# Optimization experiments

Measured on AMD Instinct MI355X. Metric: run time of the kernel, lower is better.

Reference implementation:

```python
"""Hybrid diffusion / flow-matching trunk: DEPTH layers, context-prefix serving step.

Every layer uses the same weights for context and latent tokens:
  adaLN: (shift1, scale1, gate1, shift2, scale2, gate2) = SiLU(cond) @ w_ada[l] + b_ada[l]
         (cond = c_ctx for context tokens, c for latent tokens).
  sub-layer 1: RMSNorm -> modulate -> one combined input projection whose columns feed
    A  chunked spatial-gating MLP (8 groups x 128 ch, 128-position chunks, bidirectional),
    B  softmax attention, 8 heads x 128: latent queries use a 2-D neighbourhood window
       (min(8,ROWS) x 16, clamped, over the GRID_W=64 grid) with a learned 2-D relative
       bias and 2-D axial rotary, plus ALL context keys in one softmax; context queries
       attend to all context keys (no position),
    C  bidirectional HGRN2 (8 heads, key dim 128, value dim 128), chunkwise scans; latent
       scans start from the cached final context state of the same direction,
    and three per-channel sigmoid branch gates. Each branch is lifted to D_MODEL, gated,
    summed and sent through one output projection; post-RMSNorm; gated residual.
  sub-layer 2: RMSNorm -> modulate -> SwiGLU FFN -> post-RMSNorm -> gated residual.

Inputs: x_prompt (BATCH, SEQ, D), x_sample (DEC_BATCH, DEC_SEQ, D),
  cache_attn_k, cache_attn_v (DEC_BATCH, DEPTH, PAST_LEN, 8, 128),
  state_hgrn (DEC_BATCH, DEPTH, 2, 8, 128, 128)  [axis 2: forward, backward],
  c (DEC_BATCH, D), c_ctx (D,), then the weights.
Returns (y_prompt, y_sample, new_attn_k, new_attn_v, new_state_hgrn):
  y_prompt (BATCH, SEQ, D), y_sample (DEC_BATCH, DEC_SEQ, D),
  new_attn_k, new_attn_v (BATCH, DEPTH, SEQ, 8, 128),
  new_state_hgrn (BATCH, DEPTH, 2, 8, 128, 128).
"""
import jax, jax.numpy as jnp
from jax import lax

D_MODEL = 2048
BATCH = 32
SEQ = 256
DEPTH = 4
DEC_BATCH = 2
DEC_SEQ = 1024
PAST_LEN = 512

GRID_W = 64
A_GROUPS = 8
A_GROUP_DIM = 128
A_WIDTH = A_GROUPS * A_GROUP_DIM
A_CHUNK = 128
B_HEADS = 8
B_HEAD_DIM = 128
B_WIDTH = B_HEADS * B_HEAD_DIM
NB_ROWS_MAX = 8
NB_COLS = 16
ROPE_THETA = 10000.0
CTX_Q_BLOCK = 128
C_HEADS = 8
C_KEY_DIM = 128
C_VAL_DIM = 128
C_FWIDTH = C_HEADS * C_KEY_DIM
C_VWIDTH = C_HEADS * C_VAL_DIM
C_CHUNK = 32
D_FF = -(-8 * D_MODEL // (3 * 256)) * 256
NORM_EPS = 1e-6
NEG_INF = -1e30
IN_SIZES = (A_WIDTH, A_WIDTH, B_WIDTH, B_WIDTH, B_WIDTH, C_FWIDTH, C_FWIDTH, C_FWIDTH,
            C_VWIDTH, C_VWIDTH, D_MODEL, D_MODEL, D_MODEL)
IN_WIDTH = sum(IN_SIZES)


def rmsnorm(x, g=None):
    xf = x.astype(jnp.float32)
    y = xf * lax.rsqrt(jnp.mean(xf * xf, -1, keepdims=True) + NORM_EPS)
    if g is not None:
        y = y * g.astype(jnp.float32)
    return y.astype(x.dtype)


def layernorm_plain(x):
    xf = x.astype(jnp.float32)
    mu = jnp.mean(xf, -1, keepdims=True)
    var = jnp.mean(jnp.square(xf - mu), -1, keepdims=True)
    return ((xf - mu) * lax.rsqrt(var + NORM_EPS)).astype(x.dtype)


def split_cols(z):
    out, start = [], 0
    for size in IN_SIZES:
        out.append(z[..., start:start + size])
        start += size
    return out


def ada_mod(cond, w_ada_l, b_ada_l):
    m = jax.nn.silu(cond) @ w_ada_l + b_ada_l
    return jnp.split(m[:, None, :], 6, axis=-1)


def axial_rope(x):
    n, hd = x.shape[1], x.shape[-1]
    ax = hd // 2
    pos = jnp.arange(n)
    inv = ROPE_THETA ** (-jnp.arange(0, ax, 2, dtype=jnp.float32) / ax)

    def rot(xa, p):
        ang = p.astype(jnp.float32)[:, None] * inv[None, :]
        ang = jnp.concatenate([ang, ang], -1)[None, :, None, :]
        x1, x2 = jnp.split(xa, 2, axis=-1)
        return xa * jnp.cos(ang) + jnp.concatenate([-x2, x1], -1) * jnp.sin(ang)

    xf = x.astype(jnp.float32)
    out = jnp.concatenate([rot(xf[..., :ax], pos // GRID_W), rot(xf[..., ax:], pos % GRID_W)], -1)
    return out.astype(x.dtype)


def chunk_mlp(u, v, w_s, b_s):
    bsz, n, _ = u.shape
    u = jax.nn.gelu(u)
    v = layernorm_plain(jax.nn.gelu(v))
    vr = v.reshape(bsz, n // A_CHUNK, A_CHUNK, A_GROUPS, A_GROUP_DIM)
    z = jnp.einsum('gts,bnsgc->bntgc', w_s, vr) + b_s.T[:, :, None]
    return u * z.reshape(bsz, n, A_WIDTH)


def ctx_attention(q, k, v):
    bsz, n, h, hd = q.shape
    scale = hd ** -0.5
    qb = q.reshape(bsz, n // CTX_Q_BLOCK, CTX_Q_BLOCK, h, hd).swapaxes(0, 1)

    def block(q_blk):
        s = jnp.einsum('bqhd,blhd->bhql', q_blk, k).astype(jnp.float32) * scale
        p = jax.nn.softmax(s, axis=-1).astype(v.dtype)
        return jnp.einsum('bhql,blhd->bqhd', p, v)

    return lax.map(block, qb).swapaxes(0, 1).reshape(bsz, n, h, hd)


def nbhd_attention(q, k, v, k_ctx, v_ctx, rpb):
    bsz, n, h, hd = q.shape
    rows = n // GRID_W
    wr = min(NB_ROWS_MAX, rows)
    scale = hd ** -0.5
    grid = lambda t: t.reshape(bsz, rows, GRID_W, h, hd)
    qg, kg, vg = grid(q), grid(k), grid(v)
    cols = jnp.arange(GRID_W)
    c_start = jnp.clip(cols - NB_COLS // 2, 0, GRID_W - NB_COLS)
    col_ok = (cols[None, :] >= c_start[:, None]) & (cols[None, :] < c_start[:, None] + NB_COLS)
    dc_idx = jnp.clip(cols[None, :] - cols[:, None] + NB_COLS - 1, 0, 2 * NB_COLS - 2)
    rpb_cols = rpb[:, :, dc_idx]
    n_loc = wr * GRID_W

    def row_block(r):
        r_start = jnp.clip(r - wr // 2, 0, rows - wr)
        q_r = lax.dynamic_index_in_dim(qg, r, axis=1, keepdims=False)
        k_r = lax.dynamic_slice_in_dim(kg, r_start, wr, axis=1)
        v_r = lax.dynamic_slice_in_dim(vg, r_start, wr, axis=1)
        dr_idx = r_start + jnp.arange(wr) - r + NB_ROWS_MAX - 1
        bias = jnp.take(rpb_cols, dr_idx, axis=1).transpose(0, 2, 1, 3).astype(jnp.float32)
        s_loc = jnp.einsum('bqhd,bjkhd->bhqjk', q_r, k_r).astype(jnp.float32) * scale + bias[None]
        s_loc = jnp.where(col_ok[:, None, :], s_loc, NEG_INF)
        s_ctx = jnp.einsum('bqhd,blhd->bhql', q_r, k_ctx).astype(jnp.float32) * scale
        s = jnp.concatenate([s_loc.reshape(bsz, h, GRID_W, n_loc), s_ctx], -1)
        p = jax.nn.softmax(s, axis=-1).astype(v.dtype)
        p_loc = p[..., :n_loc].reshape(bsz, h, GRID_W, wr, GRID_W)
        return (jnp.einsum('bhqjk,bjkhd->bqhd', p_loc, v_r)
                + jnp.einsum('bhql,blhd->bqhd', p[..., n_loc:], v_ctx))

    o = lax.map(row_block, jnp.arange(rows))
    return o.swapaxes(0, 1).reshape(bsz, n, h, hd)


def hgrn_lower_bounds(lb_logits):
    p = jax.nn.softmax(lb_logits.astype(jnp.float32), axis=1)
    cs = jnp.cumsum(p, axis=1)
    return cs - cs[:, :1]


def hgrn_gates(z, lb):
    zf = z.astype(jnp.float32)
    log_f = jnp.logaddexp(jnp.log(lb), jnp.log1p(-lb) + jax.nn.log_sigmoid(zf))
    k = (1.0 - lb) * jax.nn.sigmoid(-zf)
    return log_f, k


def hgrn_scan(q, k, v, log_f, s0):
    bsz, n, h, _ = q.shape
    dv = v.shape[-1]
    nch = n // C_CHUNK

    def chunks(t):
        return t.astype(jnp.float32).reshape(bsz, nch, C_CHUNK, h, t.shape[-1]).swapaxes(0, 1)

    causal = jnp.tril(jnp.ones((C_CHUNK, C_CHUNK), dtype=bool))[None, :, :, None, None]

    def step(state, xs):
        qc, kc, vc, lf = xs
        b = jnp.cumsum(lf, axis=1)
        o_inter = jnp.einsum('bthd,bhde->bthe', qc * jnp.exp(b), state)
        decay = jnp.exp(jnp.where(causal, b[:, :, None] - b[:, None, :], -jnp.inf))
        attn = jnp.einsum('bthd,bshd,btshd->bhts', qc, kc, decay)
        o_intra = jnp.einsum('bhts,bshe->bthe', attn, vc)
        b_last = b[:, -1]
        state = (jnp.exp(b_last)[..., None] * state
                 + jnp.einsum('bshd,bshe->bhde', kc * jnp.exp(b_last[:, None] - b), vc))
        return state, o_inter + o_intra

    s_fin, o = lax.scan(step, s0.astype(jnp.float32), (chunks(q), chunks(k), chunks(v), chunks(log_f)))
    return o.swapaxes(0, 1).reshape(bsz, n, h, dv), s_fin


def hgrn_bidir(q, k_f, k_b, log_f_f, log_f_b, v, s0_f, s0_b):
    o_f, s_f = hgrn_scan(q, k_f, v, log_f_f, s0_f)
    rev = lambda t: jnp.flip(t, axis=1)
    o_b, s_b = hgrn_scan(rev(q), rev(k_b), rev(v), rev(log_f_b), s0_b)
    return o_f + rev(o_b), s_f, s_b


def swiglu(h, w_i, w_o):
    up, gate = jnp.split(h @ w_i, 2, axis=-1)
    return (jax.nn.silu(gate) * up) @ w_o


def trunk_layer(x, cond, p, lb, l, ctx):
    bsz, n, _ = x.shape
    sh1, sc1, g1, sh2, sc2, g2 = ada_mod(cond, p['w_ada'][l], p['b_ada'][l])
    gains = p['norm_g'][l]
    h = rmsnorm(x, gains[0]) * (1.0 + sc1) + sh1
    (a_u, a_v, b_q, b_k, b_v, c_q, c_ff, c_fb, c_i, c_g,
     gt_a, gt_b, gt_c) = split_cols(h @ p['w_in'][l])
    y_a = chunk_mlp(a_u, a_v, p['a_w'][l], p['a_b'][l])
    heads = lambda t: t.reshape(bsz, n, B_HEADS, B_HEAD_DIM)
    q, k, v = heads(b_q), heads(b_k), heads(b_v)
    if ctx is None:
        o_b = ctx_attention(q, k, v)
        s0_f = jnp.zeros((bsz, C_HEADS, C_KEY_DIM, C_VAL_DIM), jnp.float32)
        s0_b = s0_f
    else:
        k_ctx, v_ctx, s0_f, s0_b = ctx
        o_b = nbhd_attention(axial_rope(q), axial_rope(k), v, k_ctx, v_ctx, p['rpb'][l])
    y_b = o_b.reshape(bsz, n, B_WIDTH)
    chead = lambda t, d: t.reshape(bsz, n, C_HEADS, d)
    log_f_f, k_f = hgrn_gates(c_ff, lb[0, l])
    log_f_b, k_b = hgrn_gates(c_fb, lb[1, l])
    o_c, s_f, s_b = hgrn_bidir(chead(jax.nn.silu(c_q), C_KEY_DIM), chead(k_f, C_KEY_DIM), chead(k_b, C_KEY_DIM),
                               chead(log_f_f, C_KEY_DIM), chead(log_f_b, C_KEY_DIM), chead(c_i, C_VAL_DIM),
                               s0_f, s0_b)
    y_c = rmsnorm(o_c).reshape(bsz, n, C_VWIDTH).astype(x.dtype) * jax.nn.silu(c_g)
    merged = (jax.nn.sigmoid(gt_a) * (y_a @ p['w_up_a'][l])
              + jax.nn.sigmoid(gt_b) * (y_b @ p['w_up_b'][l])
              + jax.nn.sigmoid(gt_c) * (y_c @ p['w_up_c'][l]))
    x = x + g1 * rmsnorm(merged @ p['w_out'][l], gains[1])
    h2 = rmsnorm(x, gains[2]) * (1.0 + sc2) + sh2
    x = x + g2 * rmsnorm(swiglu(h2, p['w_ffn_in'][l], p['w_ffn_out'][l]), gains[3])
    if ctx is None:
        return x, (k, v, jnp.stack([s_f, s_b], axis=1))
    return x, None


def setup_inputs(seed: int = 0) -> dict:
    key = jax.random.key(seed)
    ks = jax.random.split(key, 22)
    nrm = lambda kk, shape, s: jax.random.normal(kk, shape, jnp.float32) * s
    return {
        'x_prompt': nrm(ks[0], (BATCH, SEQ, D_MODEL), 1.0),
        'x_sample': nrm(ks[1], (DEC_BATCH, DEC_SEQ, D_MODEL), 1.0),
        'cache_attn_k': nrm(ks[2], (DEC_BATCH, DEPTH, PAST_LEN, B_HEADS, B_HEAD_DIM), 1.0),
        'cache_attn_v': nrm(ks[3], (DEC_BATCH, DEPTH, PAST_LEN, B_HEADS, B_HEAD_DIM), 1.0),
        'state_hgrn': nrm(ks[4], (DEC_BATCH, DEPTH, 2, C_HEADS, C_KEY_DIM, C_VAL_DIM), 0.3),
        'c': nrm(ks[5], (DEC_BATCH, D_MODEL), 1.0),
        'c_ctx': nrm(ks[6], (D_MODEL,), 1.0),
        'w_ada': nrm(ks[7], (DEPTH, D_MODEL, 6 * D_MODEL), 0.5 * D_MODEL ** -0.5),
        'b_ada': nrm(ks[8], (DEPTH, 6 * D_MODEL), 0.02),
        'norm_g': 1.0 + nrm(ks[9], (DEPTH, 4, D_MODEL), 0.02),
        'w_in': nrm(ks[10], (DEPTH, D_MODEL, IN_WIDTH), D_MODEL ** -0.5),
        'a_spatial_w': nrm(ks[11], (DEPTH, A_GROUPS, A_CHUNK, A_CHUNK), A_CHUNK ** -0.5),
        'a_spatial_b': 1.0 + nrm(ks[12], (DEPTH, A_GROUPS, A_CHUNK), 0.1),
        'nb_rpb': nrm(ks[13], (DEPTH, B_HEADS, 2 * NB_ROWS_MAX - 1, 2 * NB_COLS - 1), 0.5),
        'hgrn_lb_logits': nrm(ks[14], (2, DEPTH, C_FWIDTH), 0.5),
        'w_up_a': nrm(ks[15], (DEPTH, A_WIDTH, D_MODEL), A_WIDTH ** -0.5),
        'w_up_b': nrm(ks[16], (DEPTH, B_WIDTH, D_MODEL), B_WIDTH ** -0.5),
        'w_up_c': nrm(ks[17], (DEPTH, C_VWIDTH, D_MODEL), C_VWIDTH ** -0.5),
        'w_out': nrm(ks[18], (DEPTH, D_MODEL, D_MODEL), D_MODEL ** -0.5),
        'w_ffn_in': nrm(ks[19], (DEPTH, D_MODEL, 2 * D_FF), D_MODEL ** -0.5),
        'w_ffn_out': nrm(ks[20], (DEPTH, D_FF, D_MODEL), D_FF ** -0.5),
    }


def reference(x_prompt, x_sample, cache_attn_k, cache_attn_v, state_hgrn, c, c_ctx,
              w_ada, b_ada, norm_g, w_in, a_spatial_w, a_spatial_b, nb_rpb, hgrn_lb_logits,
              w_up_a, w_up_b, w_up_c, w_out, w_ffn_in, w_ffn_out):
    p = {'w_ada': w_ada, 'b_ada': b_ada, 'norm_g': norm_g, 'w_in': w_in,
         'a_w': a_spatial_w, 'a_b': a_spatial_b, 'rpb': nb_rpb,
         'w_up_a': w_up_a, 'w_up_b': w_up_b, 'w_up_c': w_up_c, 'w_out': w_out,
         'w_ffn_in': w_ffn_in, 'w_ffn_out': w_ffn_out}
    lb = hgrn_lower_bounds(hgrn_lb_logits)

    y_prompt = x_prompt
    ks_, vs_, ss_ = [], [], []
    for l in range(DEPTH):
        y_prompt, (k_l, v_l, s_l) = trunk_layer(y_prompt, c_ctx[None, :], p, lb, l, None)
        ks_.append(k_l)
        vs_.append(v_l)
        ss_.append(s_l)
    new_attn_k = jnp.stack(ks_, axis=1)
    new_attn_v = jnp.stack(vs_, axis=1)
    new_state_hgrn = jnp.stack(ss_, axis=1)

    y_sample = x_sample
    for l in range(DEPTH):
        ctx = (cache_attn_k[:, l], cache_attn_v[:, l], state_hgrn[:, l, 0], state_hgrn[:, l, 1])
        y_sample, _ = trunk_layer(y_sample, c, p, lb, l, ctx)

    return (y_prompt, y_sample, new_attn_k, new_attn_v, new_state_hgrn)
```

## Files before the change

### kernel.hip

```cpp
#include <hip/hip_runtime.h>
#include <cstdio>
#include <cstdint>
namespace pg8 {
#define PG8_LAS __attribute__((address_space(3)))
typedef unsigned short bf16_t;
typedef short bf16x8 __attribute__((ext_vector_type(8)));
typedef float f32x4 __attribute__((ext_vector_type(4)));
typedef unsigned u32x4 __attribute__((ext_vector_type(4)));
constexpr int BM = 256, BK = 64, HALF = 128, HTB = HALF * BK * 2  , STAGE_BYTES = 8 * HTB, NXCD = 8, WGM = 8;

__host__ __device__ __forceinline__ int lds_byte(int r, int c) { const int st = (r >> 4) * 2 + (c >> 5), rr = r & 15, cc = c & 31, ob = rr * 64 + cc * 2; return st * 1024 + (ob ^ (((ob >> 9) & 1) << 5)); }
__host__ __device__ __forceinline__ void stage_rc(int b, int& R, int& C) { const int st = b / 1024, sb = b % 1024, swz = sb ^ (((sb >> 9) & 1) << 5); R = (st >> 1) * 16 + swz / 64; C = (st & 1) * 32 + (swz % 64) / 2; }
__host__ __device__ __forceinline__ int perm32(int rho) { const int n = rho >> 4, i = rho & 15; return 8 * (i >> 2) + 4 * n + (i & 3); }

struct Unit { int pm, pn, kq; };
struct SplitOrder {
    int G, c;
    __host__ __device__ void init(int G_, int c_) { G = G_; c = c_; }
    __host__ __device__ bool next(int i, Unit& u) const { const long L = (long)i * G + c; if (L >= 256) return false; const int t = (int)L >> 2; u.kq = (int)L & 3; u.pm = t & 7; u.pn = t >> 3; return true; }
    __device__ __forceinline__ void a_ready(const Unit&) const {}
    __device__ __forceinline__ void done(const Unit&) const {}
};
struct Gemm { const bf16_t* A; const bf16_t* Bt; int M, N, K, lda, ldb, koff; };

struct StaticOrder {
    int nM, nN, nwg, G, c;
    __host__ __device__ void init(int M, int N, int G_, int c_) { nM = M / BM; nN = N / BM; nwg = nM * nN; G = G_; c = c_; }
    __host__ __device__ bool next(int i, Unit& u) const {
        const long L = (long)i * G + c; if (L >= nwg) return false;
        int wgid = (int)L; { const int q = nwg / NXCD, r = nwg % NXCD, xcd = wgid % NXCD, off = wgid / NXCD; wgid = (xcd < r ? xcd * (q + 1) : r * (q + 1) + (xcd - r) * q) + off; }
        const int nig = WGM * nN, gid = wgid / nig, fm = gid * WGM, gsz = (nM - fm) < WGM ? (nM - fm) : WGM;
        u.pm = fm + ((wgid % nig) % gsz); u.pn = (wgid % nig) / gsz; u.kq = 0; return true;
    }
    __device__ __forceinline__ void a_ready(const Unit&) const {}
    __device__ __forceinline__ void done(const Unit&) const {}
};
template <class Epi, class Sched, bool ALIGN_EPI = false, bool SP2 = false>
__device__ __forceinline__ void gemm_phase(PG8_LAS unsigned char* lds, const Gemm g, const Sched& S, const Epi& E) {
    int tid_ = threadIdx.x; asm volatile("" : "+v"(tid_));
    const int tid = tid_, wid = __builtin_amdgcn_readfirstlane(tid >> 6), lane = tid & 63, wr = wid >> 2, wc = wid & 3, fr = lane & 15, fq = lane >> 4;
    const int K = g.K, nt = K / BK;
    unsigned voffA[2], voffB[2];
#pragma unroll
    for (int i = 0; i < 2; ++i) { int R, C; stage_rc(tid * 16 + i * 8192, R, C); const int Rb = Epi::PERM ? ((R & ~31) + perm32(R & 31)) : R;
        voffA[i] = (unsigned)(R * g.lda + C) * 2u; voffB[i] = (unsigned)(Rb * g.ldb + C) * 2u; }
    const size_t kstep = (size_t)(BK * 2);
    const size_t hstepA = (size_t)HALF * g.lda * 2, hstepB = (size_t)HALF * g.ldb * 2;
    const size_t tstepA = 2 * hstepA, tstepB = 2 * hstepB;
    const unsigned ldsw = (unsigned)wid * 1024u;
    const int aoff = lds_byte(wr * 64 + fr, fq * 8), boff = lds_byte(wc * 32 + fr, fq * 8);
#define PG8_SA(b, h) (((b) * 2 + (h)) * HTB)
#define PG8_SB(b, h) ((4 + (b) * 2 + (h)) * HTB)
#define PG8_STAGE(bufoff, gbase, voff) do { _Pragma("unroll") for (int _i = 0; _i < 2; ++_i) \
        __builtin_amdgcn_global_load_lds((const unsigned*)((const char*)(gbase) + (voff)[_i]), (PG8_LAS unsigned*)(lds + (bufoff) + ldsw + _i * 8192), 16, 0, 0); } while (0)
#define PG8_LDA(dst, b, h) do { _Pragma("unroll") for (int m = 0; m < 4; ++m) _Pragma("unroll") for (int k = 0; k < 2; ++k) dst[m][k] = *(const PG8_LAS bf16x8*)(lds + PG8_SA(b, h) + aoff + m * 2048 + k * 1024); } while (0)
#define PG8_LDB(dst, b, h) do { _Pragma("unroll") for (int n = 0; n < 2; ++n) _Pragma("unroll") for (int k = 0; k < 2; ++k) dst[n][k] = *(const PG8_LAS bf16x8*)(lds + PG8_SB(b, h) + boff + n * 2048 + k * 1024); } while (0)
#define PG8_MMA(ai, bj, At, Bt) do { __builtin_amdgcn_s_setprio(1); _Pragma("unroll") for (int m = 0; m < 4; ++m) _Pragma("unroll") for (int n = 0; n < 2; ++n) _Pragma("unroll") for (int k = 0; k < 2; ++k) \
        acc[ai][bj][m][n] = __builtin_amdgcn_mfma_f32_16x16x32_bf16(Bt[n][k], At[m][k], acc[ai][bj][m][n], 0, 0, 0); __builtin_amdgcn_s_setprio(0); } while (0)
#define PG8_WAIT_V(n) asm volatile("s_waitcnt vmcnt(" #n ")" ::: "memory")
#define PG8_WAIT_L(n) asm volatile("s_waitcnt lgkmcnt(" #n ")" ::: "memory")
#define PG8_BAR __builtin_amdgcn_s_barrier()
#define PG8_SCHED __builtin_amdgcn_sched_barrier(0)
    Unit cur, nxt; int ui = 0;
    if (!S.next(0, cur)) return;
    f32x4 acc[2][2][4][2];
#pragma unroll
    for (int a = 0; a < 2; ++a)
#pragma unroll
        for (int b = 0; b < 2; ++b)
#pragma unroll
            for (int m = 0; m < 4; ++m)
#pragma unroll
                for (int n = 0; n < 2; ++n) acc[a][b][m][n] = (f32x4){0.f, 0.f, 0.f, 0.f};
    bf16x8 At[4][2], B0[2][2], B1[2][2];
    const char* cA = (const char*)g.A + (size_t)cur.pm * tstepA + (size_t)cur.kq * g.koff; const char* cB = (const char*)g.Bt + (size_t)cur.pn * tstepB + (size_t)cur.kq * g.koff;
    S.a_ready(cur);
    if constexpr (SP2) {
        PG8_STAGE(PG8_SB(0, 0), cB, voffB); PG8_STAGE(PG8_SB(0, 1), cB + hstepB, voffB); PG8_STAGE(PG8_SA(0, 0), cA, voffA); PG8_STAGE(PG8_SA(0, 1), cA + hstepA, voffA);
        if (wr == 1) PG8_BAR;
        PG8_WAIT_V(2); PG8_BAR;
        PG8_STAGE(PG8_SB(1, 0), cB + kstep, voffB); PG8_STAGE(PG8_SA(1, 0), cA + kstep, voffA); PG8_STAGE(PG8_SB(1, 1), cB + hstepB + kstep, voffB);
        PG8_WAIT_V(6); PG8_BAR;
    } else {
        PG8_STAGE(PG8_SB(0, 0), cB, voffB); PG8_STAGE(PG8_SA(0, 0), cA, voffA); PG8_STAGE(PG8_SB(0, 1), cB + hstepB, voffB); PG8_STAGE(PG8_SA(0, 1), cA + hstepA, voffA);
        if (wr == 1) PG8_BAR;
        PG8_WAIT_V(4); PG8_BAR;
        PG8_STAGE(PG8_SB(1, 0), cB + kstep, voffB); PG8_STAGE(PG8_SA(1, 0), cA + kstep, voffA); PG8_STAGE(PG8_SB(1, 1), cB + hstepB + kstep, voffB);
        PG8_WAIT_V(6); PG8_BAR;
    }
    for (;;) {
        const bool has_next = S.next(ui + 1, nxt);
        const char* nA = has_next ? (const char*)g.A + (size_t)nxt.pm * tstepA + (size_t)nxt.kq * g.koff : cA; const char* nB = has_next ? (const char*)g.Bt + (size_t)nxt.pn * tstepB + (size_t)nxt.kq * g.koff : cB;
        for (int t = 0; t < nt; t += 2) {
            const bool last = (t == nt - 2);
            const char* a1 = cA + (size_t)(t + 1) * kstep;
            const char* a2 = last ? nA : cA + (size_t)(t + 2) * kstep; const char* b2 = last ? nB : cB + (size_t)(t + 2) * kstep;
            const char* a3 = a2 + kstep; const char* b3 = b2 + kstep;
            if (last && has_next) S.a_ready(nxt);
            if constexpr (Epi::HOOK) { if (t == Epi::H1 || t == Epi::H2) E.hook(acc, cur, t, wr, wc, fr, fq); }
            if constexpr (SP2) {
            PG8_LDB(B0, 0, 0); PG8_LDB(B1, 0, 1); PG8_SCHED; PG8_LDA(At, 0, 0); PG8_STAGE(PG8_SA(1, 1), a1 + hstepA, voffA);
            PG8_WAIT_V(8); PG8_WAIT_L(0); PG8_BAR; PG8_MMA(0, 0, At, B0); PG8_MMA(0, 1, At, B1); PG8_BAR; PG8_SCHED;
            PG8_LDA(At, 0, 1); PG8_STAGE(PG8_SB(0, 0), b2, voffB); PG8_STAGE(PG8_SB(0, 1), b2 + hstepB, voffB); PG8_STAGE(PG8_SA(0, 0), a2, voffA);
            PG8_WAIT_V(8); PG8_WAIT_L(0); PG8_BAR; PG8_MMA(1, 0, At, B0); PG8_MMA(1, 1, At, B1); PG8_BAR; PG8_SCHED;
            PG8_LDB(B0, 1, 0); PG8_LDB(B1, 1, 1); PG8_SCHED; PG8_LDA(At, 1, 0); PG8_STAGE(PG8_SA(0, 1), a2 + hstepA, voffA);
            PG8_WAIT_V(8); PG8_WAIT_L(0); PG8_BAR; PG8_MMA(0, 0, At, B0); PG8_MMA(0, 1, At, B1); PG8_BAR; PG8_SCHED;
            PG8_LDA(At, 1, 1); PG8_STAGE(PG8_SB(1, 0), b3, voffB); PG8_STAGE(PG8_SB(1, 1), b3 + hstepB, voffB); PG8_STAGE(PG8_SA(1, 0), a3, voffA);
            PG8_WAIT_V(8); PG8_WAIT_L(0); PG8_BAR; PG8_MMA(1, 0, At, B0); PG8_MMA(1, 1, At, B1); PG8_BAR; PG8_SCHED;
            } else {
            PG8_LDB(B0, 0, 0); PG8_SCHED; PG8_LDA(At, 0, 0); PG8_STAGE(PG8_SA(1, 1), a1 + hstepA, voffA);
            PG8_WAIT_L(8); PG8_BAR; PG8_WAIT_L(0); PG8_MMA(0, 0, At, B0); PG8_BAR; PG8_SCHED;
            PG8_LDB(B1, 0, 1); PG8_STAGE(PG8_SB(0, 0), b2, voffB);
            PG8_BAR; PG8_WAIT_L(0); PG8_MMA(0, 1, At, B1); PG8_BAR;
            PG8_LDA(At, 0, 1); PG8_STAGE(PG8_SA(0, 0), a2, voffA);
            PG8_BAR; PG8_WAIT_L(0); PG8_MMA(1, 0, At, B0); PG8_BAR; PG8_SCHED;
            PG8_STAGE(PG8_SB(0, 1), b2 + hstepB, voffB);
            PG8_WAIT_V(6); PG8_BAR; PG8_MMA(1, 1, At, B1); PG8_BAR;
            PG8_LDB(B0, 1, 0); PG8_SCHED; PG8_LDA(At, 1, 0); PG8_STAGE(PG8_SA(0, 1), a2 + hstepA, voffA);
            PG8_WAIT_L(8); PG8_BAR; PG8_WAIT_L(0); PG8_MMA(0, 0, At, B0); PG8_BAR; PG8_SCHED;
            PG8_LDB(B1, 1, 1); PG8_STAGE(PG8_SB(1, 0), b3, voffB);
            PG8_BAR; PG8_WAIT_L(0); PG8_MMA(0, 1, At, B1); PG8_BAR;
            PG8_LDA(At, 1, 1); PG8_STAGE(PG8_SA(1, 0), a3, voffA);
            PG8_BAR; PG8_WAIT_L(0); PG8_MMA(1, 0, At, B0); PG8_BAR; PG8_SCHED;
            PG8_STAGE(PG8_SB(1, 1), b3 + hstepB, voffB);
            PG8_WAIT_V(6); PG8_BAR; PG8_MMA(1, 1, At, B1); PG8_BAR;
            }
        }
        if constexpr (ALIGN_EPI) { if (wr == 0) PG8_BAR; }
        if constexpr (!Epi::AFTER_DRAIN) { E(acc, cur, wr, wc, fr, fq); S.done(cur); }
        if (!has_next) break;
#pragma unroll
        for (int a = 0; a < 2; ++a)
#pragma unroll
            for (int b = 0; b < 2; ++b)
#pragma unroll
                for (int m = 0; m < 4; ++m)
#pragma unroll
                    for (int n = 0; n < 2; ++n) acc[a][b][m][n] = (f32x4){0.f, 0.f, 0.f, 0.f};
        cur = nxt; cA = nA; cB = nB; ++ui;
        if constexpr (ALIGN_EPI) { if (wr == 1) PG8_BAR; }
    }
    PG8_WAIT_V(0);
    if constexpr (!ALIGN_EPI) { if (wr == 0) PG8_BAR; }
    PG8_BAR;
    if constexpr (Epi::AFTER_DRAIN) { E.fused(acc, cur, wr, wc, fr, fq, lds, wid, lane); S.done(cur); }
#undef PG8_SA
#undef PG8_SB
#undef PG8_STAGE
#undef PG8_LDA
#undef PG8_LDB
#undef PG8_MMA
#undef PG8_WAIT_V
#undef PG8_WAIT_L
#undef PG8_BAR
#undef PG8_SCHED
}
}

#define GAS __attribute__((address_space(1)))
#define LAS __attribute__((address_space(3)))
typedef unsigned short bf16;
typedef unsigned v4u __attribute__((ext_vector_type(4)));
typedef unsigned v2u __attribute__((ext_vector_type(2)));
typedef float f32x4 __attribute__((ext_vector_type(4)));

constexpr int DM = 2048, NCTX = 8192, NLAT = 2048, MTOK = 10240, DEPTH = 4;
constexpr int INW = 16384, DFF = 5632, NFI = 11264, YW = 3072;
constexpr float EPS = 1e-6f;
constexpr int NWAVES = 8, NTHR = 512;

constexpr size_t MiB = 1u << 20;
constexpr size_t WS_CTL = 0, CTL_ZERO_BYTES = 1 * MiB;
constexpr size_t WS_MOD = 1 * MiB;
constexpr size_t WS_LB = 2 * MiB;
constexpr size_t WS_ROPE = 2 * MiB + 65536;
constexpr size_t WS_WT = 4 * MiB;
constexpr size_t WL_ELEMS = 78643200;
constexpr size_t OFF_IN = 0, OFF_UP = 33554432, OFF_OUT = 39845888, OFF_FI = 44040192, OFF_FO = 67108864;
constexpr size_t WS_Z = 604 * MiB;
constexpr size_t WS_LOGF = 924 * MiB;
constexpr size_t WS_H = 1004 * MiB;
constexpr size_t WS_Y = 1044 * MiB;
constexpr size_t WS_OF = 1104 * MiB;
constexpr size_t WS_OB = 1144 * MiB;
constexpr size_t WS_TP = 1184 * MiB;
constexpr size_t TPQ = 2048 * 2048;
constexpr size_t WS_MG = 1264 * MiB;
constexpr size_t WS_T = 1304 * MiB;
constexpr size_t WS_ACT = 1384 * MiB;
constexpr size_t WS_END = 1494 * MiB;
constexpr int CW_BAR = 4096;
constexpr int CW_Q = 16384;
constexpr size_t OUT_Y = 0, OUT_K = 20971520, OUT_V = OUT_K + 33554432, OUT_S = OUT_V + 33554432, OUT_END = OUT_S + 33554432;

constexpr int LDS_BYTES = 155648;
constexpr int LDSCTL_OFF = 154624;

constexpr int PH_PRO = 0, PH_T1 = 1, PH_L0 = 2, PH_PER_LAYER = 9, PH_END = PH_L0 + DEPTH * PH_PER_LAYER;

struct Args {
    const float *x_prompt, *x_sample, *cache_k, *cache_v, *state, *c, *c_ctx, *w_ada, *b_ada, *norm_g, *w_in, *a_w, *a_b, *rpb, *lb_logits, *w_up_a, *w_up_b, *w_up_c, *w_out, *w_fi, *w_fo;
    float* out; unsigned char* ws; int ph_lo, ph_hi;
};

__device__ __forceinline__ float bf2f_lo(unsigned w) { return __uint_as_float(w << 16); }
__device__ __forceinline__ float bf2f_hi(unsigned w) { return __uint_as_float(w & 0xffff0000u); }
__device__ __forceinline__ unsigned f2bf(float f) { unsigned u = __float_as_uint(f); return (u + 0x7fffu + ((u >> 16) & 1u)) >> 16; }
typedef __bf16 bf16x2_t __attribute__((ext_vector_type(2)));
typedef float f32x2_t __attribute__((ext_vector_type(2)));
__device__ __forceinline__ unsigned cvtpk(float lo, float hi) { const f32x2_t v = {lo, hi}; return __builtin_bit_cast(unsigned, __builtin_convertvector(v, bf16x2_t)); }
__device__ __forceinline__ unsigned pk2(float lo, float hi) { return cvtpk(lo, hi); }
__device__ __forceinline__ void unpack8(const v4u w, float (&f)[8]) {
    f[0] = bf2f_lo(w.x); f[1] = bf2f_hi(w.x); f[2] = bf2f_lo(w.y); f[3] = bf2f_hi(w.y); f[4] = bf2f_lo(w.z); f[5] = bf2f_hi(w.z); f[6] = bf2f_lo(w.w); f[7] = bf2f_hi(w.w); }
__device__ __forceinline__ v4u pack8(const float (&f)[8]) { v4u w; w.x = pk2(f[0], f[1]); w.y = pk2(f[2], f[3]); w.z = pk2(f[4], f[5]); w.w = pk2(f[6], f[7]); return w; }
__device__ __forceinline__ float wave_sum(float v) {
#pragma unroll
    for (int o = 1; o < 64; o <<= 1) v += __shfl_xor(v, o);
    return v;
}
__device__ __forceinline__ float sigmoidf_(float x) { return __builtin_amdgcn_rcpf(1.0f + __builtin_amdgcn_exp2f(-1.4426950408889634f * x)); }
__device__ __forceinline__ float siluf_(float x) { return x * __builtin_amdgcn_rcpf(1.0f + __builtin_amdgcn_exp2f(-1.4426950408889634f * x)); }
__device__ __forceinline__ float gelu_tanh_(float x) { const float y = (-1.4426950408889634f * 1.5957691216057308f) * (x + 0.044715f * x * x * x); return x * __builtin_amdgcn_rcpf(1.0f + __builtin_amdgcn_exp2f(y)); }

#define XB_TMO      128
#define XB_XCNT(j)  (256  + 64 * (j))
#define XB_XSUB(j)  (1280 + 64 * (j))
#define XB_XGEN(j)  (2304 + 64 * (j))
#define XB_TOP      3328
#define XB_TOPGEN   3392
#define XCD_BAR_WORDS 3456
#define XB_SPIN_CAP (1u << 18)
__device__ __forceinline__ unsigned xb_ld(unsigned* p)              { return __hip_atomic_load(p, __ATOMIC_RELAXED, __HIP_MEMORY_SCOPE_AGENT); }
__device__ __forceinline__ unsigned xb_add(unsigned* p, unsigned v) { return __hip_atomic_fetch_add(p, v, __ATOMIC_RELAXED, __HIP_MEMORY_SCOPE_AGENT); }
__device__ __forceinline__ unsigned xb_xcc_id() { return (unsigned)__builtin_amdgcn_s_getreg((3 << 11) | 20) & 0xFu; }
#define XB_SPIN(cond, bar) do { unsigned _sp = 0; while (cond) { __builtin_amdgcn_s_sleep(1); \
    if ((++_sp & 255u) == 0u) { if (xb_ld(&(bar)[XB_TMO])) break; if (_sp > XB_SPIN_CAP) { atomicAdd(&(bar)[XB_TMO], 1u); break; } } } } while (0)
struct XcdBarrier { unsigned* bar; unsigned x; volatile LAS unsigned* st; };
__device__ __forceinline__ XcdBarrier xcd_barrier_post(unsigned* bar, volatile LAS unsigned* st) {
    XcdBarrier b; b.bar = bar; b.x = xb_xcc_id(); b.st = st;
    if (threadIdx.x == 0) (void)xb_add(&bar[XB_XCNT(b.x)], 1u);
    return b;
}
__device__ __forceinline__ void xcd_barrier_complete(unsigned* bar, unsigned x, unsigned& nloc, unsigned& nx) {
    const unsigned G = gridDim.x * gridDim.y * gridDim.z;
    unsigned sum, cnt, mine, sp = 0u;
    for (;;) {
        sum = 0u; cnt = 0u; mine = 0u;
#pragma unroll
        for (unsigned j = 0; j < 16; ++j) { const unsigned c = xb_ld(&bar[XB_XCNT(j)]); sum += c; cnt += (c > 0u) ? 1u : 0u; mine = (j == x) ? c : mine; }
        if (sum == G) break;
        __builtin_amdgcn_s_sleep(1);
        if ((++sp & 255u) == 0u) { if (xb_ld(&bar[XB_TMO])) break; if (sp > XB_SPIN_CAP) { atomicAdd(&bar[XB_TMO], 1u); break; } }
    }
    nloc = mine > 0u ? mine : 1u; nx = cnt > 0u ? cnt : 1u;
}
__device__ __forceinline__ void xcd_barrier(const XcdBarrier& b) {
    asm volatile("s_waitcnt vmcnt(0)" ::: "memory");
    __syncthreads();
    if (threadIdx.x == 0) {
        unsigned* bar = b.bar;
        __builtin_amdgcn_s_waitcnt(0);
        unsigned nloc = b.st[0], nx = b.st[1];
        if (nloc == 0u) { xcd_barrier_complete(bar, b.x, nloc, nx); b.st[0] = nloc; b.st[1] = nx; }
        const unsigned old = xb_add(&bar[XB_XSUB(b.x)], 1u);
        const unsigned gen = old / nloc;
        if (old + 1u == (gen + 1u) * nloc) {
            __builtin_amdgcn_fence(__ATOMIC_RELEASE, "agent");
            asm volatile("s_waitcnt vmcnt(0)" ::: "memory");
            const unsigned og = xb_add(&bar[XB_TOP], 1u);
            const unsigned tg = og / nx;
            if (og + 1u == (tg + 1u) * nx) xb_add(&bar[XB_TOPGEN], 1u);
            else XB_SPIN(xb_ld(&bar[XB_TOPGEN]) == tg, bar);
            __builtin_amdgcn_fence(__ATOMIC_ACQUIRE, "agent");
            xb_add(&bar[XB_XGEN(b.x)], 1u);
            asm volatile("s_waitcnt vmcnt(0)" ::: "memory");
        } else {
            XB_SPIN(xb_ld(&bar[XB_XGEN(b.x)]) == gen, bar);
            __builtin_amdgcn_fence(__ATOMIC_ACQUIRE, "agent");
            asm volatile("s_waitcnt vmcnt(0)" ::: "memory");
        }
    }
    __syncthreads();
}

struct EpiIn {
    static constexpr bool PERM = true, AFTER_DRAIN = false, HOOK = false; static constexpr int H1 = -1, H2 = -1, NST = 16;
    bf16* Z; float* LOGF; const float* lbp  ; float* outK; float* outV;
    template <int KIND>
    __device__ __forceinline__ void body(const f32x4 (&acc)[2][2][4][2], const pg8::Unit& u, int wr, int wc, int fr, int fq) const {
        const int row0 = u.pm * 256 + wr * 64 + fr, colt = u.pn * 256 + wc * 32 + 8 * fq;
        const int seg = u.pn >> 2;
#pragma unroll
        for (int ai = 0; ai < 2; ++ai)
#pragma unroll
            for (int m = 0; m < 4; ++m) {
                const int row = row0 + ai * 128 + m * 16;
                bf16* zrow = Z + (size_t)row * INW + colt;
#pragma unroll
                for (int bj = 0; bj < 2; ++bj) {
                    float v[8];
#pragma unroll
                    for (int j = 0; j < 4; ++j) { v[j] = acc[ai][bj][m][0][j]; v[4 + j] = acc[ai][bj][m][1][j]; }
                    if (KIND == 5) {
                        const int c2 = colt + bj * 128 - 6144;
                        const float* lb = lbp + (seg - 6) * 4096 + (c2 & 1023);
                        float o[8];
#pragma unroll
                        for (int j = 0; j < 8; ++j) { const float b = lb[j]; o[j] = 1.4426950408889634f * logf(b + (1.0f - b) * sigmoidf_(v[j])); }
                        float* dst = LOGF + (size_t)row * 2048 + c2;
                        *(f32x4*)dst = (f32x4){o[0], o[1], o[2], o[3]}; *(f32x4*)(dst + 4) = (f32x4){o[4], o[5], o[6], o[7]};
                    } else {
                        if (KIND == 4) {
                            if (row < NCTX) { float* dst = (seg == 3 ? outK : outV) + ((size_t)(row >> 8) * 1024 + (row & 255)) * 1024 + (colt + bj * 128 - (seg == 3 ? 3072 : 4096));
                                *(f32x4*)dst = (f32x4){v[0], v[1], v[2], v[3]}; *(f32x4*)(dst + 4) = (f32x4){v[4], v[5], v[6], v[7]}; }
                        }
                        if (KIND == 1) {
#pragma unroll
                            for (int j = 0; j < 8; ++j) v[j] = gelu_tanh_(v[j]);
                        }
                        if (KIND == 2) {
#pragma unroll
                            for (int j = 0; j < 8; ++j) v[j] = siluf_(v[j]);
                        }
                        if (KIND == 3) {
#pragma unroll
                            for (int j = 0; j < 8; ++j) v[j] = sigmoidf_(v[j]);
                        }
                        *(v4u*)(zrow + bj * 128) = pack8(v);
                    }
                }
                asm volatile("" ::: "memory");
            }
    }
    __device__ __forceinline__ void operator()(const f32x4 (&acc)[2][2][4][2], const pg8::Unit& u, int wr, int wc, int fr, int fq) const {
        const int seg = u.pn >> 2;
        if (seg >= 10) body<3>(acc, u, wr, wc, fr, fq);
        else if (seg == 0 || seg == 1) body<1>(acc, u, wr, wc, fr, fq);
        else if (seg == 5 || seg == 9) body<2>(acc, u, wr, wc, fr, fq);
        else if (seg == 3 || seg == 4) body<4>(acc, u, wr, wc, fr, fq);
        else if (seg == 6 || seg == 7) body<5>(acc, u, wr, wc, fr, fq);
        else body<0>(acc, u, wr, wc, fr, fq);
    }
};
struct EpiUpK {
    static constexpr bool PERM = true, AFTER_DRAIN = false, HOOK = true; static constexpr int H1 = 16, H2 = 32, NST = 16;
    const bf16* Zg  ; bf16* MG;
    __device__ __forceinline__ void hook(f32x4 (&acc)[2][2][4][2], const pg8::Unit& u, int t, int wr, int wc, int fr, int fq) const {
        int frl = fr, fql = fq; asm volatile("" : "+v"(frl), "+v"(fql));
        const int row0 = u.pm * 256 + wr * 64 + frl, colt = u.pn * 256 + wc * 32 + 8 * fql;
        const bf16* zn = Zg + (t == 16 ? 0 : 2048);
#pragma unroll
        for (int ai = 0; ai < 2; ++ai) {
            v4u nw[4][2], dw[4][2];
#pragma unroll
            for (int m = 0; m < 4; ++m)
#pragma unroll
                for (int bj = 0; bj < 2; ++bj) { const size_t ro = (size_t)(row0 + ai * 128 + m * 16) * INW + colt + bj * 128; nw[m][bj] = *(const v4u*)(zn + ro); dw[m][bj] = *(const v4u*)(zn + 2048 + ro); }
#pragma unroll
            for (int m = 0; m < 4; ++m)
#pragma unroll
                for (int bj = 0; bj < 2; ++bj) {
                    float gn[8], gd[8]; unpack8(nw[m][bj], gn); unpack8(dw[m][bj], gd);
#pragma unroll
                    for (int j = 0; j < 4; ++j) { acc[ai][bj][m][0][j] *= gn[j] * __builtin_amdgcn_rcpf(gd[j]); acc[ai][bj][m][1][j] *= gn[4 + j] * __builtin_amdgcn_rcpf(gd[4 + j]); }
                }
            asm volatile("" ::: "memory");
        }
    }
    __device__ __forceinline__ void operator()(const f32x4 (&acc)[2][2][4][2], const pg8::Unit& u, int wr, int wc, int fr, int fq) const {
        const int row0 = u.pm * 256 + wr * 64 + fr, colt = u.pn * 256 + wc * 32 + 8 * fq;
#pragma unroll
        for (int ai = 0; ai < 2; ++ai)
#pragma unroll
            for (int m = 0; m < 4; ++m) {
                const int row = row0 + ai * 128 + m * 16;
#pragma unroll
                for (int bj = 0; bj < 2; ++bj) {
                    const int col = colt + bj * 128;
                    float g[8]; unpack8(*(const v4u*)(Zg + 4096 + (size_t)row * INW + col), g);
                    float v[8];
#pragma unroll
                    for (int j = 0; j < 4; ++j) { v[j] = acc[ai][bj][m][0][j] * g[j]; v[4 + j] = acc[ai][bj][m][1][j] * g[4 + j]; }
                    *(v4u*)(MG + (size_t)row * DM + col) = pack8(v);
                }
                asm volatile("" ::: "memory");
            }
    }
};
struct EpiBf16P {
    static constexpr bool PERM = true, AFTER_DRAIN = false, HOOK = false; static constexpr int H1 = -1, H2 = -1, NST = 16;
    bf16* C; int ldc; size_t kq_stride;
    __device__ __forceinline__ void operator()(const f32x4 (&acc)[2][2][4][2], const pg8::Unit& u, int wr, int wc, int fr, int fq) const {
        const int row0 = u.pm * 256 + wr * 64 + fr, colt = u.pn * 256 + wc * 32 + 8 * fq;
#pragma unroll
        for (int ai = 0; ai < 2; ++ai)
#pragma unroll
            for (int m = 0; m < 4; ++m) {
                bf16* rp = C + (size_t)u.kq * kq_stride + (size_t)(row0 + ai * 128 + m * 16) * ldc + colt;
#pragma unroll
                for (int bj = 0; bj < 2; ++bj) { float v[8];
#pragma unroll
                    for (int j = 0; j < 4; ++j) { v[j] = acc[ai][bj][m][0][j]; v[4 + j] = acc[ai][bj][m][1][j]; }
                    *(v4u*)(rp + bj * 128) = pack8(v); }
            }
    }
};
struct EpiSwi {
    static constexpr bool PERM = true, AFTER_DRAIN = false, HOOK = false; static constexpr int H1 = -1, H2 = -1, NST = 16;
    bf16* ACT;
    __device__ __forceinline__ void operator()(const f32x4 (&acc)[2][2][4][2], const pg8::Unit& u, int wr, int wc, int fr, int fq) const {
        const int row0 = u.pm * 256 + wr * 64 + fr, colt = u.pn * 128 + wc * 32 + 8 * fq;
#pragma unroll
        for (int ai = 0; ai < 2; ++ai)
#pragma unroll
            for (int m = 0; m < 4; ++m) {
                float v[8];
#pragma unroll
                for (int j = 0; j < 4; ++j) { v[j] = siluf_(acc[ai][1][m][0][j]) * acc[ai][0][m][0][j]; v[4 + j] = siluf_(acc[ai][1][m][1][j]) * acc[ai][0][m][1][j]; }
                *(v4u*)(ACT + (size_t)(row0 + ai * 128 + m * 16) * DFF + colt) = pack8(v);
            }
    }
};

struct Ctx {
    LAS unsigned char* lds; int tid, lane, wave, vcu, G;
};

__device__ __forceinline__ void cvt_item(const float* W, int N, int k0, int n0, bf16* dst, int dld, int drow0, int dcol0, LAS float* scr, int lane) {
    const float* src = W + (size_t)(k0 + (lane >> 4)) * N + n0 + 4 * (lane & 15);
    f32x4 v[16];
#pragma unroll
    for (int i = 0; i < 16; ++i) v[i] = *(const f32x4*)(src + (size_t)(4 * i) * N);
#pragma unroll
    for (int i = 0; i < 16; ++i) { LAS float* s = scr + (4 * i + (lane >> 4)) * 65 + 4 * (lane & 15); s[0] = v[i].x; s[1] = v[i].y; s[2] = v[i].z; s[3] = v[i].w; }
    asm volatile("s_waitcnt lgkmcnt(0)" ::: "memory");
    const int c = lane & 7;
#pragma unroll
    for (int j = 0; j < 8; ++j) { const int n = (lane >> 3) + 8 * j; const LAS float* s = scr + (8 * c) * 65 + n;
        v4u o; o.x = pk2(s[0 * 65], s[1 * 65]); o.y = pk2(s[2 * 65], s[3 * 65]); o.z = pk2(s[4 * 65], s[5 * 65]); o.w = pk2(s[6 * 65], s[7 * 65]);
        *(v4u*)(dst + (size_t)(drow0 + n) * dld + dcol0 + 8 * c) = o; }
    asm volatile("s_waitcnt lgkmcnt(0)" ::: "memory");
}
constexpr int IT_IN = 32 * 256, IT_UP = 16 * 32, IT_OUT = 32 * 32, IT_FI = 32 * 176, IT_FO = 88 * 32, IT_LAYER = IT_IN + 3 * IT_UP + IT_OUT + IT_FI + IT_FO;
__device__ __forceinline__ void cvt_layer_item(const Args& a, int l, int r, LAS float* scr, int lane) {
    bf16* wl = (bf16*)(a.ws + WS_WT) + (size_t)l * WL_ELEMS;
    if (r < IT_IN) { const int kb = r / 256, nb = r % 256; cvt_item(a.w_in + (size_t)l * DM * INW, INW, 64 * kb, 64 * nb, wl + OFF_IN, DM, 64 * nb, 64 * kb, scr, lane); return; }
    r -= IT_IN;
    if (r < 3 * IT_UP) { const int br = r / IT_UP, q = r % IT_UP, kb = q / 32, nb = q % 32;
        const float* w = (br == 0 ? a.w_up_a : (br == 1 ? a.w_up_b : a.w_up_c)) + (size_t)l * 1024 * DM;
        cvt_item(w, DM, 64 * kb, 64 * nb, wl + OFF_UP, YW, 64 * nb, 1024 * br + 64 * kb, scr, lane); return; }
    r -= 3 * IT_UP;
    if (r < IT_OUT) { const int kb = r / 32, nb = r % 32; cvt_item(a.w_out + (size_t)l * DM * DM, DM, 64 * kb, 64 * nb, wl + OFF_OUT, DM, 64 * nb, 64 * kb, scr, lane); return; }
    r -= IT_OUT;
    if (r < IT_FI) { const int kb = r / 176, nb = r % 176; const int n0 = 64 * nb;
        const int drow = (n0 < DFF) ? (256 * (n0 / 128) + (n0 % 128)) : (256 * ((n0 - DFF) / 128) + 128 + ((n0 - DFF) % 128));
        cvt_item(a.w_fi + (size_t)l * DM * NFI, NFI, 64 * kb, n0, wl + OFF_FI, DM, drow, 64 * kb, scr, lane); return; }
    r -= IT_FI;
    { const int kb = r / 32, nb = r % 32; cvt_item(a.w_fo + (size_t)l * DFF * DM, DM, 64 * kb, 64 * nb, wl + OFF_FO, DFF, 64 * nb, 64 * kb, scr, lane); }
}
__device__ __forceinline__ void phase_prologue(const Args& a, const Ctx& F) {
    unsigned char* ws = a.ws;
    {
        LAS float* scr = (LAS float*)(F.lds + F.wave * 16640);
        const int gw = F.vcu * NWAVES + F.wave, NGW = F.G * NWAVES;
        for (int it = gw; it < IT_LAYER; it += NGW) cvt_layer_item(a, 0, it, scr, F.lane);
    }
    __syncthreads();
    {
        LAS float* sc = (LAS float*)F.lds;
        LAS float* red = (LAS float*)(F.lds + 24576);
        float* MOD = (float*)(ws + WS_MOD);
        for (int i = F.tid; i < 3 * DM; i += NTHR) { const int ci = i / DM, k = i % DM; const float x = (ci == 0) ? a.c_ctx[k] : a.c[(ci - 1) * DM + k]; sc[i] = x / (1.0f + expf(-x)); }
        __syncthreads();
        const int cx = F.tid & 31, kg = F.tid >> 5;
        for (int u = F.vcu; u < 4 * 96; u += F.G) {
            const int l = u / 96, cb = u % 96;
            const float* wp = a.w_ada + ((size_t)l * DM + 128 * kg) * 12288 + 128 * cb + 4 * cx;
            f32x4 a0 = {0.f, 0.f, 0.f, 0.f}, a1 = a0, a2 = a0;
#pragma unroll 8
            for (int k = 0; k < 128; ++k) { const f32x4 w = *(const f32x4*)(wp + (size_t)k * 12288);
                const float s0 = sc[128 * kg + k], s1 = sc[DM + 128 * kg + k], s2 = sc[2 * DM + 128 * kg + k];
                a0 += w * s0; a1 += w * s1; a2 += w * s2; }
#pragma unroll
            for (int j = 0; j < 4; ++j) { red[(kg * 3 + 0) * 128 + 4 * cx + j] = a0[j]; red[(kg * 3 + 1) * 128 + 4 * cx + j] = a1[j]; red[(kg * 3 + 2) * 128 + 4 * cx + j] = a2[j]; }
            __syncthreads();
            if (F.tid < 384) { const int ci = F.tid / 128, col = F.tid % 128; float s = 0.f;
#pragma unroll
                for (int g = 0; g < 16; ++g) s += red[(g * 3 + ci) * 128 + col];
                MOD[(size_t)(l * 3 + ci) * 12288 + 128 * cb + col] = s + a.b_ada[l * 12288 + 128 * cb + col]; }
            __syncthreads();
        }
    }
    {
        float* LB = (float*)(ws + WS_LB); float* ROPE = (float*)(ws + WS_ROPE);
        for (int i = F.vcu * NTHR + F.tid; i < 2048; i += F.G * NTHR) {
            const int dir = i / 1024, f = i % 1024;
            float x[4], mx = -3.0e38f;
#pragma unroll
            for (int l = 0; l < 4; ++l) { x[l] = a.lb_logits[(dir * 4 + l) * 1024 + f]; mx = fmaxf(mx, x[l]); }
            float e[4], s = 0.f;
#pragma unroll
            for (int l = 0; l < 4; ++l) { e[l] = expf(x[l] - mx); s += e[l]; }
            float cs = 0.f;
#pragma unroll
            for (int l = 0; l < 4; ++l) { if (l > 0) cs += e[l] / s; LB[(dir * 4 + l) * 1024 + f] = cs; }
            const int p = i / 32, fi = i % 32;
            const float inv = powf(10000.0f, -(float)(2 * fi) / 64.0f), ang = (float)p * inv;
            ROPE[2 * i] = cosf(ang); ROPE[2 * i + 1] = sinf(ang);
        }
    }
}

__device__ __forceinline__ void rownorm_phase(const Args& a, const Ctx& F, bool first, const bf16* T, const float* gate  , const float* gpost,
                                              bool write_h, const float* gn, const float* scv, const float* shv  ) {
    float* X = a.out + OUT_Y; bf16* H = (bf16*)(a.ws + WS_H); const bf16* TP = (const bf16*)(a.ws + WS_TP);
    LAS float* V1 = (LAS float*)F.lds; LAS float* V2 = V1 + 3 * DM; LAS float* V3 = V2 + 3 * DM;
    __syncthreads();
    for (int i = F.tid; i < 3 * DM; i += NTHR) { const int ci = i / DM, c = i % DM;
        if (T) V1[i] = gate[(size_t)ci * 12288 + c] * gpost[c];
        if (write_h) { V2[i] = gn[c] * (1.0f + scv[(size_t)ci * 12288 + c]); V3[i] = shv[(size_t)ci * 12288 + c]; } }
    __syncthreads();
    const int gw = F.vcu * NWAVES + F.wave, NGW = F.G * NWAVES;
    for (int m = gw; m < MTOK; m += NGW) {
        const int ci = (m < NCTX) ? 0 : 1 + ((m - NCTX) >> 10);
        const float* xr = first ? ((m < NCTX) ? a.x_prompt + (size_t)m * DM : a.x_sample + (size_t)(m - NCTX) * DM) : X + (size_t)m * DM;
        f32x4 x[8];
#pragma unroll
        for (int j = 0; j < 8; ++j) x[j] = *((const f32x4*)xr + F.lane + 64 * j);
        if (T) {
            f32x4 t[8]; float ss = 0.f;
#pragma unroll
            for (int j = 0; j < 8; ++j) {
                if (m < NCTX) { const v2u w = *((const v2u*)(T + (size_t)m * DM) + F.lane + 64 * j); t[j] = (f32x4){bf2f_lo(w.x), bf2f_hi(w.x), bf2f_lo(w.y), bf2f_hi(w.y)}; }
                else { const v2u* tp = (const v2u*)(TP + (size_t)(m - NCTX) * DM) + F.lane + 64 * j; const v2u w0 = tp[0], w1 = tp[TPQ / 4], w2 = tp[2 * (TPQ / 4)], w3 = tp[3 * (TPQ / 4)];
                    t[j] = (f32x4){(bf2f_lo(w0.x) + bf2f_lo(w1.x)) + (bf2f_lo(w2.x) + bf2f_lo(w3.x)), (bf2f_hi(w0.x) + bf2f_hi(w1.x)) + (bf2f_hi(w2.x) + bf2f_hi(w3.x)),
                                   (bf2f_lo(w0.y) + bf2f_lo(w1.y)) + (bf2f_lo(w2.y) + bf2f_lo(w3.y)), (bf2f_hi(w0.y) + bf2f_hi(w1.y)) + (bf2f_hi(w2.y) + bf2f_hi(w3.y))}; }
                ss += (t[j].x * t[j].x + t[j].y * t[j].y) + (t[j].z * t[j].z + t[j].w * t[j].w); }
            const float r = 1.0f / sqrtf(wave_sum(ss) * (1.0f / DM) + EPS);
#pragma unroll
            for (int j = 0; j < 8; ++j) { const f32x4 v1 = *((const LAS f32x4*)(V1 + ci * DM) + F.lane + 64 * j); x[j] += v1 * (t[j] * r); }
        }
        if (T || first) {
#pragma unroll
            for (int j = 0; j < 8; ++j) *((f32x4*)(X + (size_t)m * DM) + F.lane + 64 * j) = x[j];
        }
        if (write_h) {
            float ss = 0.f;
#pragma unroll
            for (int j = 0; j < 8; ++j) ss += (x[j].x * x[j].x + x[j].y * x[j].y) + (x[j].z * x[j].z + x[j].w * x[j].w);
            const float r = 1.0f / sqrtf(wave_sum(ss) * (1.0f / DM) + EPS);
#pragma unroll
            for (int j = 0; j < 8; ++j) { const f32x4 v2 = *((const LAS f32x4*)(V2 + ci * DM) + F.lane + 64 * j), v3 = *((const LAS f32x4*)(V3 + ci * DM) + F.lane + 64 * j);
                const f32x4 h = x[j] * r * v2 + v3;
                v2u w; w.x = pk2(h.x, h.y); w.y = pk2(h.z, h.w);
                *((v2u*)(H + (size_t)m * DM) + F.lane + 64 * j) = w; }
        }
    }
    __syncthreads();
}

__device__ __forceinline__ void phase_ycnorm(const Args& a, const Ctx& F) {
    const float* OFp = (const float*)(a.ws + WS_OF); const float* OBp = (const float*)(a.ws + WS_OB);
    const bf16* Z = (const bf16*)(a.ws + WS_Z); bf16* Y = (bf16*)(a.ws + WS_Y);
    const int gw = F.vcu * NWAVES + F.wave, NGW = F.G * NWAVES;
    for (int m = gw; m < MTOK; m += NGW) {
        float o[16]; float ss = 0.f;
#pragma unroll
        for (int j = 0; j < 4; ++j) { const f32x4 p = *((const f32x4*)(OFp + (size_t)m * 1024 + 16 * F.lane) + j), q = *((const f32x4*)(OBp + (size_t)m * 1024 + 16 * F.lane) + j);
            const f32x4 s = p + q; o[4 * j] = s.x; o[4 * j + 1] = s.y; o[4 * j + 2] = s.z; o[4 * j + 3] = s.w; ss += (s.x * s.x + s.y * s.y) + (s.z * s.z + s.w * s.w); }
        ss += __shfl_xor(ss, 1); ss += __shfl_xor(ss, 2); ss += __shfl_xor(ss, 4);
        const float r = 1.0f / sqrtf(ss * (1.0f / 128.0f) + EPS);
        float g0[8], g1[8];
        unpack8(*(const v4u*)(Z + (size_t)m * INW + 9216 + 16 * F.lane), g0); unpack8(*(const v4u*)(Z + (size_t)m * INW + 9216 + 16 * F.lane + 8), g1);
        float y0[8], y1[8];
#pragma unroll
        for (int j = 0; j < 8; ++j) { y0[j] = o[j] * r * g0[j]; y1[j] = o[8 + j] * r * g1[j]; }
        *(v4u*)(Y + (size_t)m * YW + 2048 + 16 * F.lane) = pack8(y0); *(v4u*)(Y + (size_t)m * YW + 2048 + 16 * F.lane + 8) = pack8(y1);
    }
}

typedef short bf16x8 __attribute__((ext_vector_type(8)));
typedef short s16x4 __attribute__((ext_vector_type(4)));
typedef float f32x16 __attribute__((ext_vector_type(16)));
typedef __bf16 bf16x4_t __attribute__((ext_vector_type(4)));
#define MFMA32(a, b, c) __builtin_amdgcn_mfma_f32_32x32x16_bf16((a), (b), (c), 0, 0, 0)
__device__ __forceinline__ bf16x8 pack_regs(const f32x16& x, int s) {
    v4u p; p.x = cvtpk(x[8 * s], x[8 * s + 1]); p.y = cvtpk(x[8 * s + 2], x[8 * s + 3]); p.z = cvtpk(x[8 * s + 4], x[8 * s + 5]); p.w = cvtpk(x[8 * s + 6], x[8 * s + 7]);
    return __builtin_bit_cast(bf16x8, p);
}
__device__ __forceinline__ s16x4 tr_read(const LAS unsigned char* p) { return __builtin_bit_cast(s16x4, __builtin_amdgcn_ds_read_tr16_b64_v4bf16((LAS bf16x4_t*)p)); }
__device__ __forceinline__ bf16x8 tr_pair(const LAS unsigned char* lo, const LAS unsigned char* hi) { const s16x4 a = tr_read(lo), b = tr_read(hi); return __builtin_shufflevector(a, b, 0, 1, 2, 3, 4, 5, 6, 7); }
constexpr float ATT_SCALE = 0.08838834764831845f;
constexpr int KP = 272, VP = 320;
constexpr int ATT_K_OFF = 0, ATT_V_OFF = 256 * KP, ATT_RPB_OFF = ATT_V_OFF + 256 * VP;
struct AttnW { f32x16 O[4]; float m, l; };
template <int MODE, bool QLDS>
__device__ __forceinline__ void attn_tile(AttnW& W, const bf16x8 (&qf)[8], const LAS unsigned char* Ql, const LAS unsigned char* Kl, const LAS unsigned char* Vl, int kt0, int lane, const LAS float* rpb_row, int kc0, int qc) {
    const int r = lane & 31, h = lane >> 5;
    f32x16 sacc;
#pragma unroll
    for (int i = 0; i < 16; ++i) sacc[i] = 0.f;
    const LAS unsigned char* kp = Kl + (kt0 + r) * KP + 16 * h;
#pragma unroll
    for (int ks = 0; ks < 8; ++ks) { const bf16x8 a = *(const LAS bf16x8*)(kp + 32 * ks); const bf16x8 q = QLDS ? *(const LAS bf16x8*)(Ql + 32 * ks) : qf[ks]; sacc = MFMA32(a, q, sacc); }
    float mt = -1.0e30f;
    if (MODE == 1) {
        const int c_start = min(max(qc - 8, 0), 48);
        const int kb = kc0 + 4 * h - c_start;
        const LAS float* bp = rpb_row + (kc0 + 4 * h - qc + 15);
#pragma unroll
        for (int i = 0; i < 16; ++i) { const int off = (i & 3) + 8 * (i >> 2); const bool ok = (unsigned)(kb + off) < 16u;
            const float bias = bp[ok ? off : (qc - kc0 - 4 * h)];
            const float v = ok ? (sacc[i] * ATT_SCALE + bias) : -1.0e30f; sacc[i] = v; mt = fmaxf(mt, v); }
    } else {
#pragma unroll
        for (int i = 0; i < 16; ++i) { sacc[i] *= ATT_SCALE; mt = fmaxf(mt, sacc[i]); }
    }
    mt = fmaxf(mt, __shfl_xor(mt, 32));
    const float mn = fmaxf(W.m, mt), alpha = __expf(W.m - mn);
    float ls = 0.f;
#pragma unroll
    for (int i = 0; i < 16; ++i) { const float e = (MODE == 1 && sacc[i] < -1.0e29f) ? 0.f : __expf(sacc[i] - mn); sacc[i] = e; ls += e; }
    ls += __shfl_xor(ls, 32);
    W.l = W.l * alpha + ls; W.m = mn;
    if (__any(alpha != 1.0f)) {
#pragma unroll
        for (int dt = 0; dt < 4; ++dt)
#pragma unroll
            for (int i = 0; i < 16; ++i) W.O[dt][i] *= alpha;
    }
    const bf16x8 pb0 = pack_regs(sacc, 0), pb1 = pack_regs(sacc, 1);
    const int g = (lane >> 4) & 1, q4 = (lane & 15) >> 2, p4 = lane & 3;
    const LAS unsigned char* vp = Vl + (kt0 + 4 * h + q4) * VP + 32 * g + 8 * p4;
#pragma unroll
    for (int dt = 0; dt < 4; ++dt) {
        const bf16x8 v0 = tr_pair(vp + 64 * dt, vp + 64 * dt + 8 * VP);
        const bf16x8 v1 = tr_pair(vp + 64 * dt + 16 * VP, vp + 64 * dt + 24 * VP);
        W.O[dt] = MFMA32(v0, pb0, W.O[dt]); W.O[dt] = MFMA32(v1, pb1, W.O[dt]);
    }
}
__device__ __forceinline__ void attn_init(AttnW& W) {
    W.m = -1.0e30f; W.l = 0.f;
#pragma unroll
    for (int dt = 0; dt < 4; ++dt)
#pragma unroll
        for (int i = 0; i < 16; ++i) W.O[dt][i] = 0.f;
}
__device__ __forceinline__ void attn_store_dt(const f32x16& O, float inv, bf16* yrow, int dt, int h) {
#pragma unroll
    for (int g4 = 0; g4 < 4; ++g4) { v2u w; w.x = cvtpk(O[4 * g4] * inv, O[4 * g4 + 1] * inv); w.y = cvtpk(O[4 * g4 + 2] * inv, O[4 * g4 + 3] * inv);
        *(v2u*)(yrow + 32 * dt + 8 * g4 + 4 * h) = w; }
}

__device__ __forceinline__ void unitAttnCtx(const Args& a, const Ctx& F, int unit) {
    const int hd = unit & 7, b = unit >> 3;
    const bf16* Z = (const bf16*)(a.ws + WS_Z); bf16* Y = (bf16*)(a.ws + WS_Y);
    const LAS unsigned char* Kl = F.lds + ATT_K_OFF; const LAS unsigned char* Vl = F.lds + ATT_V_OFF;
    for (int p = F.tid; p < 4096; p += NTHR) { const int key = p >> 4, c16 = p & 15; const bf16* src = Z + (size_t)(b * 256 + key) * INW + hd * 128 + 8 * c16;
        *(LAS v4u*)(F.lds + ATT_K_OFF + key * KP + 16 * c16) = *(const v4u*)(src + 3072); *(LAS v4u*)(F.lds + ATT_V_OFF + key * VP + 16 * c16) = *(const v4u*)(src + 4096); }
    AttnW W; attn_init(W); bf16x8 qf[8];
    const int r = F.lane & 31, h = F.lane >> 5;
    const int mq = b * 256 + 32 * F.wave + r;
    { const bf16* qp = Z + (size_t)mq * INW + 2048 + hd * 128 + 8 * h;
#pragma unroll
      for (int ks = 0; ks < 8; ++ks) qf[ks] = __builtin_bit_cast(bf16x8, *(const v4u*)(qp + 16 * ks)); }
    __syncthreads();
#pragma unroll 1
    for (int kt = 0; kt < 8; ++kt) attn_tile<0, false>(W, qf, nullptr, Kl, Vl, 32 * kt, F.lane, nullptr, 0, 0);
    const float inv = 1.0f / W.l;
    bf16* yrow = Y + (size_t)mq * YW + 1024 + hd * 128;
#pragma unroll
    for (int dt = 0; dt < 4; ++dt) attn_store_dt(W.O[dt], inv, yrow, dt, h);
    __syncthreads();
}
constexpr int LQ_OFF = 0, LK_OFF = 64 * KP, LV_OFF = LK_OFF + 128 * KP, LRPB_OFF = LV_OFF + 128 * VP;
__device__ __forceinline__ void unitAttnLat(const Args& a, const Ctx& F, int l, int unit) {
    const int gr = unit & 15, hd = (unit >> 4) & 7, b = unit >> 7;
    const bf16* Z = (const bf16*)(a.ws + WS_Z); bf16* Y = (bf16*)(a.ws + WS_Y);
    const float* ROPE = (const float*)(a.ws + WS_ROPE);
    const LAS unsigned char* Kl = F.lds + LK_OFF; const LAS unsigned char* Vl = F.lds + LV_OFF; LAS float* rp = (LAS float*)(F.lds + LRPB_OFF);
    const int r = F.lane & 31, h = F.lane >> 5, qh = F.wave & 1, kt = F.wave >> 1;
    const int qc = 32 * qh + r;
    const int r_start = min(max(gr - 4, 0), 8);
    const int mq = NCTX + b * 1024 + gr * 64 + qc;
    __syncthreads();
    for (int i = F.tid; i < 15 * 31; i += NTHR) rp[i] = a.rpb[(size_t)(l * 8 + hd) * 465 + i];
    {
        const int qq = F.tid >> 3, half = (F.tid >> 2) & 1, sp = F.tid & 3, pos = half ? qq : gr;
        const bf16* src = Z + (size_t)(NCTX + b * 1024 + gr * 64 + qq) * INW + 2048 + hd * 128 + 64 * half + 8 * sp;
        const float* rt = ROPE + 2 * (pos * 32 + 8 * sp);
        float x[8], y[8], lo[8], hi[8]; unpack8(*(const v4u*)src, x); unpack8(*(const v4u*)(src + 32), y);
#pragma unroll
        for (int j4 = 0; j4 < 4; ++j4) { const f32x4 cssn = *(const f32x4*)(rt + 4 * j4);
            lo[2 * j4] = x[2 * j4] * cssn.x - y[2 * j4] * cssn.y; hi[2 * j4] = y[2 * j4] * cssn.x + x[2 * j4] * cssn.y;
            lo[2 * j4 + 1] = x[2 * j4 + 1] * cssn.z - y[2 * j4 + 1] * cssn.w; hi[2 * j4 + 1] = y[2 * j4 + 1] * cssn.z + x[2 * j4 + 1] * cssn.w; }
        LAS unsigned char* d = F.lds + LQ_OFF + qq * KP + 2 * (64 * half + 8 * sp);
        *(LAS v4u*)d = pack8(lo); *(LAS v4u*)(d + 64) = pack8(hi);
    }
    AttnW W; attn_init(W);
    const LAS unsigned char* Ql = F.lds + LQ_OFF + qc * KP + 16 * h;
    const bf16x8 qdummy[8] = {};
#pragma unroll 1
    for (int chn = 0; chn < 8; ++chn) {
        __syncthreads();
        if (chn < 4) {
#pragma unroll 1
            for (int job = F.tid; job < 1024; job += NTHR) {
                const int key = job >> 3, half = (job >> 2) & 1, sp = job & 3;
                const int kr = r_start + 2 * chn + (key >> 6), kc = key & 63, pos = half ? kc : kr;
                const bf16* src = Z + (size_t)(NCTX + b * 1024 + kr * 64 + kc) * INW + 3072 + hd * 128 + 64 * half + 8 * sp;
                const float* rt = ROPE + 2 * (pos * 32 + 8 * sp);
                float x[8], y[8], lo[8], hi[8]; unpack8(*(const v4u*)src, x); unpack8(*(const v4u*)(src + 32), y);
#pragma unroll
                for (int j4 = 0; j4 < 4; ++j4) { const f32x4 cssn = *(const f32x4*)(rt + 4 * j4);
                    lo[2 * j4] = x[2 * j4] * cssn.x - y[2 * j4] * cssn.y; hi[2 * j4] = y[2 * j4] * cssn.x + x[2 * j4] * cssn.y;
                    lo[2 * j4 + 1] = x[2 * j4 + 1] * cssn.z - y[2 * j4 + 1] * cssn.w; hi[2 * j4 + 1] = y[2 * j4 + 1] * cssn.z + x[2 * j4 + 1] * cssn.w; }
                LAS unsigned char* d = F.lds + LK_OFF + key * KP + 2 * (64 * half + 8 * sp);
                *(LAS v4u*)d = pack8(lo); *(LAS v4u*)(d + 64) = pack8(hi);
            }
#pragma unroll 2
            for (int p = F.tid; p < 2048; p += NTHR) { const int key = p >> 4, c16 = p & 15; const int kr = r_start + 2 * chn + (key >> 6), kc = key & 63;
                *(LAS v4u*)(F.lds + LV_OFF + key * VP + 16 * c16) = *(const v4u*)(Z + (size_t)(NCTX + b * 1024 + kr * 64 + kc) * INW + 4096 + hd * 128 + 8 * c16); }
        } else {
#pragma unroll 2
            for (int p = F.tid; p < 2048; p += NTHR) { const int key = p >> 4, c16 = p & 15;
                const size_t off = ((size_t)(b * 4 + l) * 512 + 128 * (chn - 4) + key) * 1024 + hd * 128 + 8 * c16;
                const f32x4 k0 = *(const f32x4*)(a.cache_k + off), k1 = *(const f32x4*)(a.cache_k + off + 4), v0 = *(const f32x4*)(a.cache_v + off), v1 = *(const f32x4*)(a.cache_v + off + 4);
                v4u kw, vw; kw.x = cvtpk(k0.x, k0.y); kw.y = cvtpk(k0.z, k0.w); kw.z = cvtpk(k1.x, k1.y); kw.w = cvtpk(k1.z, k1.w);
                vw.x = cvtpk(v0.x, v0.y); vw.y = cvtpk(v0.z, v0.w); vw.z = cvtpk(v1.x, v1.y); vw.w = cvtpk(v1.z, v1.w);
                *(LAS v4u*)(F.lds + LK_OFF + key * KP + 16 * c16) = kw; *(LAS v4u*)(F.lds + LV_OFF + key * VP + 16 * c16) = vw; }
        }
        __syncthreads();
        if (chn < 4) {
            const int kr = r_start + 2 * chn + (kt >> 1), dr = kr - gr + 7;
            attn_tile<1, true>(W, qdummy, Ql, Kl, Vl, 32 * kt, F.lane, rp + dr * 31, 32 * (kt & 1), qc);
        } else {
            attn_tile<0, true>(W, qdummy, Ql, Kl, Vl, 32 * kt, F.lane, nullptr, 0, 0);
        }
    }
    __syncthreads();
    LAS float* ML = (LAS float*)F.lds; LAS float* OB = (LAS float*)(F.lds + 4096);
    ML[(F.wave * 2 + 0) * 64 + F.lane] = W.m; ML[(F.wave * 2 + 1) * 64 + F.lane] = W.l;
#pragma unroll
    for (int dt = 0; dt < 4; ++dt)
#pragma unroll
        for (int i = 0; i < 16; ++i) OB[(F.wave * 64 + dt * 16 + i) * 64 + F.lane] = W.O[dt][i];
    __syncthreads();
    {
        float mi[4], li[4], mt = -1.0e30f;
#pragma unroll
        for (int k = 0; k < 4; ++k) { const int w2 = 2 * k + qh; mi[k] = ML[(w2 * 2 + 0) * 64 + F.lane]; li[k] = ML[(w2 * 2 + 1) * 64 + F.lane]; mt = fmaxf(mt, mi[k]); }
        float wk[4], lt = 0.f;
#pragma unroll
        for (int k = 0; k < 4; ++k) { wk[k] = __expf(mi[k] - mt); lt += wk[k] * li[k]; }
        const float inv = 1.0f / lt;
#pragma unroll
        for (int k = 0; k < 4; ++k) wk[k] *= inv;
        bf16* yrow = Y + (size_t)mq * YW + 1024 + hd * 128 + 32 * kt + 4 * h;
#pragma unroll
        for (int g4 = 0; g4 < 4; ++g4) {
            float o[4];
#pragma unroll
            for (int i = 0; i < 4; ++i) { float sacc = 0.f;
#pragma unroll
                for (int k = 0; k < 4; ++k) sacc += wk[k] * OB[((2 * k + qh) * 64 + kt * 16 + 4 * g4 + i) * 64 + F.lane];
                o[i] = sacc; }
            v2u w; w.x = cvtpk(o[0], o[1]); w.y = cvtpk(o[2], o[3]);
            *(v2u*)(yrow + 8 * g4) = w;
            asm volatile("" ::: "memory");
        }
    }
    __syncthreads();
}

constexpr int AW_OFF = 0, AV_OFF = 128 * KP, AST_OFF = AV_OFF + 128 * VP;
__device__ __forceinline__ void unitA(const Args& a, const Ctx& F, int l, int unit) {
    const int ch = unit >> 3, g = unit & 7, m0 = ch * 128;
    const bf16* Z = (const bf16*)(a.ws + WS_Z); bf16* Y = (bf16*)(a.ws + WS_Y);
    LAS float* st = (LAS float*)(F.lds + AST_OFF);
    __syncthreads();
#pragma unroll 4
    for (int i = 0; i < 16; ++i) {
        const int s = 16 * F.wave + i;
        const bf16* rp = Z + (size_t)(m0 + s) * INW + 1024 + 16 * F.lane;
        float x0[8], x1[8]; unpack8(*(const v4u*)rp, x0); unpack8(*(const v4u*)(rp + 8), x1);
        float sm = 0.f, sq = 0.f;
#pragma unroll
        for (int j = 0; j < 8; ++j) { sm += x0[j] + x1[j]; sq += x0[j] * x0[j] + x1[j] * x1[j]; }
        sm = wave_sum(sm); sq = wave_sum(sq);
        const float mean = sm * (1.0f / 1024.0f), var = fmaxf(sq * (1.0f / 1024.0f) - mean * mean, 0.f);
        if (F.lane == 0) { st[s] = mean; st[128 + s] = 1.0f / sqrtf(var + EPS); }
    }
    {
        const int t = F.tid >> 2, s0 = 32 * (F.tid & 3);
        const float* wp = a.a_w + ((size_t)(l * 8 + g) * 128 + t) * 128 + s0;
#pragma unroll
        for (int q = 0; q < 4; ++q) { const f32x4 w0 = *(const f32x4*)(wp + 8 * q), w1 = *(const f32x4*)(wp + 8 * q + 4);
            v4u o; o.x = cvtpk(w0.x, w0.y); o.y = cvtpk(w0.z, w0.w); o.z = cvtpk(w1.x, w1.y); o.w = cvtpk(w1.z, w1.w);
            *(LAS v4u*)(F.lds + AW_OFF + t * KP + 2 * (s0 + 8 * q)) = o; }
    }
    __syncthreads();
    {
        const int s = F.tid >> 2, c0 = 32 * (F.tid & 3);
        const float mean = st[s], rstd = st[128 + s];
        const bf16* rp = Z + (size_t)(m0 + s) * INW + 1024 + 128 * g + c0;
#pragma unroll
        for (int q = 0; q < 4; ++q) { float x[8]; unpack8(*(const v4u*)(rp + 8 * q), x);
#pragma unroll
            for (int j = 0; j < 8; ++j) x[j] = (x[j] - mean) * rstd;
            *(LAS v4u*)(F.lds + AV_OFF + s * VP + 2 * (c0 + 8 * q)) = pack8(x); }
    }
    __syncthreads();
    const int lane = F.lane, r = lane & 31, h = lane >> 5, gq = (lane >> 4) & 1, q4 = (lane & 15) >> 2, p4 = lane & 3;
    const int ttile = F.wave & 3, ct0 = 2 * (F.wave >> 2);
    f32x16 acc[2];
#pragma unroll
    for (int c2 = 0; c2 < 2; ++c2)
#pragma unroll
        for (int i = 0; i < 16; ++i) acc[c2][i] = 0.f;
    {
        const LAS unsigned char* wp = F.lds + AW_OFF + (32 * ttile + r) * KP + 16 * h;
        const LAS unsigned char* vp = F.lds + AV_OFF + (8 * h + q4) * VP + 2 * (32 * ct0 + 16 * gq) + 8 * p4;
#pragma unroll
        for (int ks = 0; ks < 8; ++ks) {
            const bf16x8 wb = *(const LAS bf16x8*)(wp + 32 * ks);
#pragma unroll
            for (int c2 = 0; c2 < 2; ++c2) {
                const LAS unsigned char* v0 = vp + 16 * ks * VP + 64 * c2;
                acc[c2] = MFMA32(tr_pair(v0, v0 + 4 * VP), wb, acc[c2]);
            }
        }
    }
    {
        const int t = 32 * ttile + r; const float bsv = a.a_b[(l * 8 + g) * 128 + t];
        const bf16* up = Z + (size_t)(m0 + t) * INW + 128 * g + 4 * h; bf16* yp = Y + (size_t)(m0 + t) * YW + 128 * g + 4 * h;
#pragma unroll
        for (int c2 = 0; c2 < 2; ++c2)
#pragma unroll
            for (int g4 = 0; g4 < 4; ++g4) {
                const int c = 32 * (ct0 + c2) + 8 * g4;
                const v2u uw = *(const v2u*)(up + c);
                v2u o; o.x = cvtpk(bf2f_lo(uw.x) * (acc[c2][4 * g4] + bsv), bf2f_hi(uw.x) * (acc[c2][4 * g4 + 1] + bsv));
                o.y = cvtpk(bf2f_lo(uw.y) * (acc[c2][4 * g4 + 2] + bsv), bf2f_hi(uw.y) * (acc[c2][4 * g4 + 3] + bsv));
                *(v2u*)(yp + c) = o;
            }
    }
    __syncthreads();
}

constexpr int HP = 272;
constexpr int HG_QD = 0, HG_KD = 32 * HP, HG_KL = 2 * 32 * HP, HG_V = 3 * 32 * HP, HG_G = 4 * 32 * HP, HG_BUF = HG_G + 512, HG_DIR = 2 * HG_BUF;
struct HgPre { v4u q[2], v[2]; f32x4 f[4]; };
__device__ __forceinline__ void hg_load(HgPre& P, const bf16* Z, const float* LOGF, size_t m, int dir, int hd, int d0) {
    const bf16* zr = Z + m * INW + hd * 128 + d0; const float* fr = LOGF + m * 2048 + dir * 1024 + hd * 128 + d0;
    P.q[0] = *(const v4u*)(zr + 5120); P.q[1] = *(const v4u*)(zr + 5128); P.v[0] = *(const v4u*)(zr + 8192); P.v[1] = *(const v4u*)(zr + 8200);
#pragma unroll
    for (int j = 0; j < 4; ++j) P.f[j] = *(const f32x4*)(fr + 4 * j);
}
template <int CTRL, int ROWMASK> __device__ __forceinline__ float dpp_add(float x) {
    return x + __int_as_float(__builtin_amdgcn_update_dpp(0, __float_as_int(x), CTRL, ROWMASK, 0xF, true)); }
__device__ __forceinline__ float scan32(float x) {
    x = dpp_add<0x111, 0xF>(x); x = dpp_add<0x112, 0xF>(x); x = dpp_add<0x114, 0xF>(x); x = dpp_add<0x118, 0xF>(x); x = dpp_add<0x142, 0xA>(x); return x; }
__device__ __forceinline__ void hg_estep(const HgPre& P, LAS unsigned char* buf, int lane_, int w4) {
    int lane = lane_; asm volatile("" : "+v"(lane));
    const int tt = lane & 31, hf = lane >> 5, d0 = 32 * w4 + 16 * hf;
    float bl[16];
#pragma unroll
    for (int j = 0; j < 16; ++j) bl[j] = scan32(P.f[j >> 2][j & 3]);
    LAS unsigned char* row = buf + tt * HP + 2 * d0;
#pragma unroll
    for (int hh = 0; hh < 2; ++hh) {
        float qd[8], kd[8], kl[8];
        float q[8]; unpack8(P.q[hh], q);
#pragma unroll
        for (int j = 0; j < 8; ++j) { const int jj = 8 * hh + j; const float bC0 = __int_as_float(__builtin_amdgcn_readlane(__float_as_int(bl[jj]), 31)), bC1 = __int_as_float(__builtin_amdgcn_readlane(__float_as_int(bl[jj]), 63)); const float bC = hf ? bC1 : bC0; const float k = 1.0f - __builtin_amdgcn_exp2f(P.f[jj >> 2][jj & 3]);
            qd[j] = q[j] * __builtin_amdgcn_exp2f(bl[jj]); kd[j] = k * __builtin_amdgcn_exp2f(fminf(-bl[jj], 115.0f)); kl[j] = k * __builtin_amdgcn_exp2f(bC - bl[jj]); }
        *(LAS v4u*)(row + HG_QD + 16 * hh) = pack8(qd); *(LAS v4u*)(row + HG_KD + 16 * hh) = pack8(kd); *(LAS v4u*)(row + HG_KL + 16 * hh) = pack8(kl);
        asm volatile("" ::: "memory");
    }
    *(LAS v4u*)(row + HG_V) = P.v[0]; *(LAS v4u*)(row + HG_V + 16) = P.v[1];
    if (tt == 31) {
#pragma unroll
        for (int j4 = 0; j4 < 4; ++j4) *(LAS f32x4*)(buf + HG_G + 4 * (d0 + 4 * j4)) = (f32x4){__builtin_amdgcn_exp2f(bl[4 * j4]), __builtin_amdgcn_exp2f(bl[4 * j4 + 1]), __builtin_amdgcn_exp2f(bl[4 * j4 + 2]), __builtin_amdgcn_exp2f(bl[4 * j4 + 3])};
    }
}
__device__ __forceinline__ void hg_mstep(f32x16 (&S)[4], const LAS unsigned char* buf, int lane_, int w4, float* Og, int c, int n, int dir, int mbase, int hd) {
    int lane = lane_; asm volatile("" : "+v"(lane));
    const int r = lane & 31, h = lane >> 5, g = (lane >> 4) & 1, q4 = (lane & 15) >> 2, p4 = lane & 3;
    f32x16 X0;
#pragma unroll
    for (int i = 0; i < 16; ++i) X0[i] = 0.f;
    {   const LAS unsigned char* kp = buf + HG_KD + r * HP + 16 * h; const LAS unsigned char* qp = buf + HG_QD + r * HP + 16 * h;
#pragma unroll
        for (int ks = 0; ks < 8; ++ks) X0 = MFMA32(*(const LAS bf16x8*)(kp + 32 * ks), *(const LAS bf16x8*)(qp + 32 * ks), X0); }
    f32x16 O0;
#pragma unroll
    for (int i = 0; i < 16; ++i) O0[i] = 0.f;
    {
        const LAS unsigned char* qp = buf + HG_QD + r * HP + 8 * h;
#pragma unroll
        for (int dt = 0; dt < 4; ++dt)
#pragma unroll
            for (int st = 0; st < 2; ++st) {
                const s16x4 lo = *(const LAS s16x4*)(qp + 2 * (32 * dt + 16 * st)), hi = *(const LAS s16x4*)(qp + 2 * (32 * dt + 16 * st + 8));
                O0 = MFMA32(__builtin_shufflevector(lo, hi, 0, 1, 2, 3, 4, 5, 6, 7), pack_regs(S[dt], st), O0);
            }
    }
#pragma unroll
    for (int i = 0; i < 16; ++i) { const int srow = (i & 3) + 8 * (i >> 2) + 4 * h; X0[i] = (srow <= r) ? X0[i] : 0.f; }
    {
        const LAS unsigned char* vp = buf + HG_V + (4 * h + q4) * HP + 2 * (32 * w4 + 16 * g) + 8 * p4;
        O0 = MFMA32(pack_regs(X0, 0), tr_pair(vp, vp + 8 * HP), O0);
        O0 = MFMA32(pack_regs(X0, 1), tr_pair(vp + 16 * HP, vp + 24 * HP), O0);
    }
    asm volatile("" ::: "memory");
    {
        const LAS float* G = (const LAS float*)(buf + HG_G);
        const LAS unsigned char* vp = buf + HG_V + (8 * h + q4) * HP + 2 * (32 * w4 + 16 * g) + 8 * p4;
        const bf16x8 vb0 = tr_pair(vp, vp + 4 * HP), vb1 = tr_pair(vp + 16 * HP, vp + 20 * HP);
#pragma unroll
        for (int dt = 0; dt < 4; ++dt) {
#pragma unroll
            for (int g4 = 0; g4 < 4; ++g4) { const f32x4 gv = *(const LAS f32x4*)(G + 32 * dt + 8 * g4 + 4 * h);
#pragma unroll
                for (int jj = 0; jj < 4; ++jj) S[dt][4 * g4 + jj] *= gv[jj]; }
            const LAS unsigned char* kp = buf + HG_KL + (8 * h + q4) * HP + 2 * (32 * dt + 16 * g) + 8 * p4;
            S[dt] = MFMA32(tr_pair(kp, kp + 4 * HP), vb0, S[dt]);
            S[dt] = MFMA32(tr_pair(kp + 16 * HP, kp + 20 * HP), vb1, S[dt]);
                }
    }
    {
        const int tb = 32 * c + 4 * h; const int p0 = dir ? (n - 1 - tb) : tb, stp = dir ? -1024 : 1024;
        float* ob = Og + (size_t)mbase * 1024 + hd * 128 + 32 * w4;
        const int o0 = p0 * 1024 + r;
#pragma unroll
        for (int i = 0; i < 16; ++i) ob[o0 + ((i & 3) + 8 * (i >> 2)) * stp] = O0[i];
    }
}
__device__ __forceinline__ void unitHgrn(const Args& a, const Ctx& F, int l, bool lat, int b, int hd) {
    const bf16* Z = (const bf16*)(a.ws + WS_Z); const float* LOGF = (const float*)(a.ws + WS_LOGF); bf16* Y = (bf16*)(a.ws + WS_Y);
    const int w4 = F.wave >> 1, lane = F.lane;
    LAS unsigned char* base = F.lds;
    const int n = lat ? 1024 : 256, mbase = lat ? NCTX + b * 1024 : b * 256, nch = n >> 5, ng = 2 * nch;
    __syncthreads();
    if ((F.wave & 1) == 0) {
        const int tt = lane & 31, d0 = 32 * w4 + 16 * (lane >> 5);
        HgPre P;
        hg_load(P, Z, LOGF, (size_t)(mbase + tt), 0, hd, d0);
        hg_estep(P, base, lane, w4);
        {   const int g1 = 1, dir1 = (g1 >= nch), c1 = g1 - dir1 * nch, p1 = 32 * c1 + tt; hg_load(P, Z, LOGF, (size_t)(mbase + (dir1 ? (n - 1 - p1) : p1)), dir1, hd, d0); }
        asm volatile("s_waitcnt lgkmcnt(0)" ::: "memory"); __builtin_amdgcn_s_barrier(); asm volatile("" ::: "memory");
#pragma unroll 1
        for (int g = 0; g < ng; ++g) {
            if (g + 1 < ng) {
                hg_estep(P, base + ((g + 1) & 1) * HG_BUF, lane, w4);
                if (g + 2 < ng) { const int g2 = g + 2, dir2 = (g2 >= nch), c2 = g2 - dir2 * nch, p2 = 32 * c2 + tt; hg_load(P, Z, LOGF, (size_t)(mbase + (dir2 ? (n - 1 - p2) : p2)), dir2, hd, d0); }
            }
            asm volatile("s_waitcnt lgkmcnt(0)" ::: "memory"); __builtin_amdgcn_s_barrier(); asm volatile("" ::: "memory");
        }
    } else {
        const int r = lane & 31, h = lane >> 5, h512 = 512 * h;
        f32x16 S[4];
        if (lat) {
            const float* sp = a.state + ((((size_t)b * 4 + l) * 2 + 0) * 8 + hd) * 16384 + 32 * w4 + r;
#pragma unroll
            for (int dt = 0; dt < 4; ++dt)
#pragma unroll
                for (int i = 0; i < 16; ++i) S[dt][i] = sp[(32 * dt + (i & 3) + 8 * (i >> 2)) * 128 + h512];
        } else {
#pragma unroll
            for (int dt = 0; dt < 4; ++dt)
#pragma unroll
                for (int i = 0; i < 16; ++i) S[dt][i] = 0.f;
        }
        asm volatile("s_waitcnt lgkmcnt(0)" ::: "memory"); __builtin_amdgcn_s_barrier(); asm volatile("" ::: "memory");
#pragma unroll 1
        for (int g = 0; g < ng; ++g) {
            const int dir = (g >= nch), c = g - dir * nch;
            if (g == nch) {
                if (!lat) {
                    float* so = a.out + OUT_S + ((((size_t)b * 4 + l) * 2 + 0) * 8 + hd) * 16384 + 32 * w4 + r;
#pragma unroll
                    for (int dt = 0; dt < 4; ++dt)
#pragma unroll
                        for (int i = 0; i < 16; ++i) { so[(32 * dt + (i & 3) + 8 * (i >> 2)) * 128 + h512] = S[dt][i]; S[dt][i] = 0.f; }
                } else {
                    const float* sp = a.state + ((((size_t)b * 4 + l) * 2 + 1) * 8 + hd) * 16384 + 32 * w4 + r;
#pragma unroll
                    for (int dt = 0; dt < 4; ++dt)
#pragma unroll
                        for (int i = 0; i < 16; ++i) S[dt][i] = sp[(32 * dt + (i & 3) + 8 * (i >> 2)) * 128 + h512];
                }
            }
            hg_mstep(S, base + (g & 1) * HG_BUF, lane, w4, (float*)(a.ws + (dir ? WS_OB : WS_OF)), c, n, dir, mbase, hd);
            asm volatile("s_waitcnt lgkmcnt(0)" ::: "memory"); __builtin_amdgcn_s_barrier(); asm volatile("" ::: "memory");
        }
        if (!lat) {
            float* so = a.out + OUT_S + ((((size_t)b * 4 + l) * 2 + 1) * 8 + hd) * 16384 + 32 * w4 + r;
#pragma unroll
            for (int dt = 0; dt < 4; ++dt)
#pragma unroll
                for (int i = 0; i < 16; ++i) so[(32 * dt + (i & 3) + 8 * (i >> 2)) * 128 + h512] = S[dt][i];
        }
    }
    __syncthreads();
    {
        const float* OFp = (const float*)(a.ws + WS_OF); const float* OBp = (const float*)(a.ws + WS_OB);
        const int e16 = 16 * (F.tid & 7);
        for (int t0 = 0; t0 < n; t0 += 64) {
            const size_t m = (size_t)(mbase + t0 + (F.tid >> 3));
            float o[16]; float ss = 0.f;
#pragma unroll
            for (int j = 0; j < 4; ++j) { const f32x4 p = *((const f32x4*)(OFp + m * 1024 + hd * 128 + e16) + j), qv = *((const f32x4*)(OBp + m * 1024 + hd * 128 + e16) + j);
                const f32x4 sv = p + qv; o[4 * j] = sv.x; o[4 * j + 1] = sv.y; o[4 * j + 2] = sv.z; o[4 * j + 3] = sv.w; ss += (sv.x * sv.x + sv.y * sv.y) + (sv.z * sv.z + sv.w * sv.w); }
            ss += __shfl_xor(ss, 1); ss += __shfl_xor(ss, 2); ss += __shfl_xor(ss, 4);
            const float rn = 1.0f / sqrtf(ss * (1.0f / 128.0f) + EPS);
            float g0[8], g1[8];
            unpack8(*(const v4u*)(Z + m * INW + 9216 + hd * 128 + e16), g0); unpack8(*(const v4u*)(Z + m * INW + 9216 + hd * 128 + e16 + 8), g1);
            float y0[8], y1[8];
#pragma unroll
            for (int j = 0; j < 8; ++j) { y0[j] = o[j] * rn * g0[j]; y1[j] = o[8 + j] * rn * g1[j]; }
            *(v4u*)(Y + m * YW + 2048 + hd * 128 + e16) = pack8(y0); *(v4u*)(Y + m * YW + 2048 + hd * 128 + e16 + 8) = pack8(y1);
        }
    }
    __syncthreads();
}

__device__ __forceinline__ const Args* args_ptr() { unsigned long long p = (unsigned long long)__builtin_amdgcn_kernarg_segment_ptr(); asm volatile("" : "+s"(p)); return (const Args*)(const void __attribute__((address_space(4)))*)p; }
__device__ __forceinline__ Ctx make_ctx() {
    Ctx F; int t = threadIdx.x; asm volatile("" : "+v"(t));
    unsigned z = 0; asm volatile("" : "+s"(z));
    F.lds = (LAS unsigned char*)(uintptr_t)z;
    F.tid = t; F.lane = t & 63; F.wave = __builtin_amdgcn_readfirstlane(t >> 6);
    F.G = gridDim.x; { const int bx = blockIdx.x; F.vcu = (F.G % 8 == 0) ? (bx % 8) * (F.G / 8) + bx / 8 : bx; }
    return F;
}
constexpr int NU_CV = 800, NU_HL = 16, NU_AL = 256, NU_HC = 256, NU_AC = 256, NU_A = 640, NU_M1 = NU_HL + NU_AL + NU_HC + NU_AC + NU_A;
#ifndef PROBE_UT
#define PROBE_UT (-1)
#endif
__device__ __forceinline__ void phase_mixers(int l, int qslot) {
    for (;;) {
        int u;
        {   const Args& a = *args_ptr(); const Ctx F = make_ctx();
            unsigned* head = (unsigned*)(a.ws + WS_CTL) + CW_Q + 64 * qslot;
            volatile LAS unsigned* bc = (volatile LAS unsigned*)(F.lds + LDSCTL_OFF) + 4;
            __syncthreads();
            if (F.tid == 0) bc[0] = __hip_atomic_fetch_add(head, 1u, __ATOMIC_RELAXED, __HIP_MEMORY_SCOPE_AGENT);
            __syncthreads();
            u = (int)bc[0]; }
        u = __builtin_amdgcn_readfirstlane(u);
        if (u < NU_HL) { for (int rr = 0; rr < (PROBE_UT == 0 ? 2 : 1); ++rr) { const Args& a = *args_ptr(); const Ctx F = make_ctx(); unitHgrn(a, F, l, true, u >> 3, u & 7); } continue; }
        u -= NU_HL;
        if (l < DEPTH - 1) {
            if (u >= 3 * NU_CV) break;
            const int trip = u / 3, pos = u - 3 * trip;
            if (pos == 2) {
                const Args& a = *args_ptr(); const Ctx F = make_ctx();
                LAS float* scr = (LAS float*)(F.lds + F.wave * 16640);
                for (int k = 0; k < 3; ++k) cvt_layer_item(a, l + 1, trip * 24 + k * 8 + F.wave, scr, F.lane);
                continue;
            }
            u = 2 * trip + pos;
            if (u >= NU_M1 - NU_HL) continue;
        } else if (u >= NU_M1 - NU_HL) break;
        if (u < NU_AL) { for (int rr = 0; rr < (PROBE_UT == 1 ? 2 : 1); ++rr) { const Args& a = *args_ptr(); const Ctx F = make_ctx(); unitAttnLat(a, F, l, u); } continue; }
        u -= NU_AL;
        if (u < NU_HC) { for (int rr = 0; rr < (PROBE_UT == 2 ? 2 : 1); ++rr) { const Args& a = *args_ptr(); const Ctx F = make_ctx(); unitHgrn(a, F, l, false, u >> 3, u & 7); } continue; }
        u -= NU_HC;
        if (u < NU_AC) { for (int rr = 0; rr < (PROBE_UT == 3 ? 2 : 1); ++rr) { const Args& a = *args_ptr(); const Ctx F = make_ctx(); unitAttnCtx(a, F, u); } continue; }
        u -= NU_AC;
        for (int rr = 0; rr < (PROBE_UT == 4 ? 2 : 1); ++rr) { const Args& a = *args_ptr(); const Ctx F = make_ctx(); unitA(a, F, l, u); }
    }
}

__global__ void __launch_bounds__(NTHR, 2) fwd(Args a_in) {
    extern __shared__ __attribute__((aligned(16))) unsigned char lds_raw[];
    volatile LAS unsigned* MISC = (volatile LAS unsigned*)((LAS unsigned char*)lds_raw + LDSCTL_OFF);
    for (int u = threadIdx.x; u < 256; u += NTHR) MISC[u] = 0u;
    __syncthreads();
    const int lo = a_in.ph_lo, hi = a_in.ph_hi;
    const bool multi = (hi - lo) > 1;
    XcdBarrier bar; bar.bar = (unsigned*)(a_in.ws + WS_CTL) + CW_BAR; bar.x = 0; bar.st = MISC;
    if (multi) bar = xcd_barrier_post((unsigned*)(a_in.ws + WS_CTL) + CW_BAR, MISC);
#ifndef PMASK
#define PMASK 0xFFFFFFFFu
#endif
#define PM(b) ((PMASK >> (b)) & 1u)
#define IN(k) (lo <= (k) && (k) < hi)
#define SEAM(k) do { if (IN(k) && IN((k) + 1)) xcd_barrier(bar); } while (0)
#ifndef PROBE_P
#define PROBE_P (-1)
#define PROBE_N 0
#define PROBE_L 1
#endif
#define REP_BEGIN(k) for (int rep = 0; rep < ((PROBE_P == (k) && l == PROBE_L) ? 1 + PROBE_N : 1); ++rep) {
#define REP_END(k) if (PROBE_P == (k) && l == PROBE_L && rep < PROBE_N) xcd_barrier(bar); }

    if (PM(0) && IN(PH_PRO)) { const int l = PROBE_L; REP_BEGIN(0) const Args& a = *args_ptr(); const Ctx F = make_ctx(); phase_prologue(a, F); REP_END(0) SEAM(PH_PRO); }
    if (PM(1) && IN(PH_T1)) { const int l = PROBE_L; REP_BEGIN(1) const Args& a = *args_ptr(); const Ctx F = make_ctx(); const float* MOD = (const float*)(a.ws + WS_MOD);
        rownorm_phase(a, F, true, nullptr, nullptr, nullptr, true, a.norm_g + 0, MOD + 1 * 2048, MOD + 0 * 2048); REP_END(1) SEAM(PH_T1); }

    for (int l = 0; l < DEPTH; ++l) {
        const int pb = PH_L0 + l * PH_PER_LAYER;
        if (PM(2) && IN(pb + 0)) { REP_BEGIN(2)
            const Args& a = *args_ptr(); const Ctx F = make_ctx(); unsigned char* ws = a.ws; const bf16* wl = (const bf16*)(ws + WS_WT) + (size_t)l * WL_ELEMS;
            pg8::Gemm g{(const bf16*)(ws + WS_H), wl + OFF_IN, MTOK, INW, DM, DM, DM, 0}; pg8::StaticOrder S; S.init(MTOK, INW, F.G, (int)blockIdx.x);
            EpiIn E{(bf16*)(ws + WS_Z), (float*)(ws + WS_LOGF), (const float*)(ws + WS_LB) + l * 1024, a.out + OUT_K + (size_t)l * 262144, a.out + OUT_V + (size_t)l * 262144};
            pg8::gemm_phase<EpiIn, pg8::StaticOrder, true, true>(F.lds, g, S, E);
            REP_END(2) SEAM(pb + 0);
        }
        if (PM(3) && IN(pb + 1)) { REP_BEGIN(3) phase_mixers(l, l + 4 * rep); REP_END(3) SEAM(pb + 1); }
        if (PM(5) && IN(pb + 3)) { REP_BEGIN(5)
            const Args& a = *args_ptr(); const Ctx F = make_ctx(); unsigned char* ws = a.ws; const bf16* wl = (const bf16*)(ws + WS_WT) + (size_t)l * WL_ELEMS;
            pg8::StaticOrder S; S.init(MTOK, DM, F.G, (int)blockIdx.x);
            pg8::Gemm g{(const bf16*)(ws + WS_Y), wl + OFF_UP, MTOK, DM, YW, YW, YW, 0}; EpiUpK E{(const bf16*)(ws + WS_Z) + 10240, (bf16*)(ws + WS_MG)};
            pg8::gemm_phase<EpiUpK, pg8::StaticOrder, true, true>(F.lds, g, S, E);
            REP_END(5) SEAM(pb + 3);
        }
        if (PM(6) && IN(pb + 4)) { REP_BEGIN(6)
            {   const Args& a = *args_ptr(); const Ctx F = make_ctx(); unsigned char* ws = a.ws; const bf16* wl = (const bf16*)(ws + WS_WT) + (size_t)l * WL_ELEMS;
                pg8::Gemm g{(const bf16*)(ws + WS_MG), wl + OFF_OUT, NCTX, DM, DM, DM, DM, 0}; pg8::StaticOrder S; S.init(NCTX, DM, F.G, (int)blockIdx.x);
                EpiBf16P E{(bf16*)(ws + WS_T), DM, 0}; pg8::gemm_phase<EpiBf16P, pg8::StaticOrder, true, true>(F.lds, g, S, E); }
            {   const Args& a = *args_ptr(); const Ctx F = make_ctx(); unsigned char* ws = a.ws; const bf16* wl = (const bf16*)(ws + WS_WT) + (size_t)l * WL_ELEMS;
                pg8::Gemm g{(const bf16*)(ws + WS_MG) + (size_t)NCTX * DM, wl + OFF_OUT, NLAT, DM, DM / 4, DM, DM, (DM / 4) * 2}; pg8::SplitOrder S; S.init(F.G, (int)blockIdx.x);
                EpiBf16P E{(bf16*)(ws + WS_TP), DM, TPQ}; pg8::gemm_phase<EpiBf16P, pg8::SplitOrder, true, true>(F.lds, g, S, E); }
            REP_END(6) SEAM(pb + 4);
        }
        if (PM(7) && IN(pb + 5)) { REP_BEGIN(7) const Args& a = *args_ptr(); const Ctx F = make_ctx(); const float* modl = (const float*)(a.ws + WS_MOD) + (size_t)l * 3 * 12288; const float* gl = a.norm_g + (size_t)l * 4 * DM;
            rownorm_phase(a, F, false, (const bf16*)(a.ws + WS_T), modl + 2 * 2048, gl + 1 * DM, true, gl + 2 * DM, modl + 4 * 2048, modl + 3 * 2048); REP_END(7) SEAM(pb + 5); }
        if (PM(8) && IN(pb + 6)) { REP_BEGIN(8)
            const Args& a = *args_ptr(); const Ctx F = make_ctx(); unsigned char* ws = a.ws; const bf16* wl = (const bf16*)(ws + WS_WT) + (size_t)l * WL_ELEMS;
            pg8::Gemm g{(const bf16*)(ws + WS_H), wl + OFF_FI, MTOK, NFI, DM, DM, DM, 0}; pg8::StaticOrder S; S.init(MTOK, NFI, F.G, (int)blockIdx.x);
            EpiSwi E{(bf16*)(ws + WS_ACT)}; pg8::gemm_phase<EpiSwi, pg8::StaticOrder, true, true>(F.lds, g, S, E);
            REP_END(8) SEAM(pb + 6);
        }
        if (PM(9) && IN(pb + 7)) { REP_BEGIN(9)
            {   const Args& a = *args_ptr(); const Ctx F = make_ctx(); unsigned char* ws = a.ws; const bf16* wl = (const bf16*)(ws + WS_WT) + (size_t)l * WL_ELEMS;
                pg8::Gemm g{(const bf16*)(ws + WS_ACT), wl + OFF_FO, NCTX, DM, DFF, DFF, DFF, 0}; pg8::StaticOrder S; S.init(NCTX, DM, F.G, (int)blockIdx.x);
                EpiBf16P E{(bf16*)(ws + WS_T), DM, 0}; pg8::gemm_phase<EpiBf16P, pg8::StaticOrder, true, true>(F.lds, g, S, E); }
            {   const Args& a = *args_ptr(); const Ctx F = make_ctx(); unsigned char* ws = a.ws; const bf16* wl = (const bf16*)(ws + WS_WT) + (size_t)l * WL_ELEMS;
                pg8::Gemm g{(const bf16*)(ws + WS_ACT) + (size_t)NCTX * DFF, wl + OFF_FO, NLAT, DM, DFF / 4, DFF, DFF, (DFF / 4) * 2}; pg8::SplitOrder S; S.init(F.G, (int)blockIdx.x);
                EpiBf16P E{(bf16*)(ws + WS_TP), DM, TPQ}; pg8::gemm_phase<EpiBf16P, pg8::SplitOrder, true, true>(F.lds, g, S, E); }
            REP_END(9) SEAM(pb + 7);
        }
        if (PM(10) && IN(pb + 8)) { REP_BEGIN(10)
            const Args& a = *args_ptr(); const Ctx F = make_ctx(); const float* MOD = (const float*)(a.ws + WS_MOD);
            const bool last = (l == DEPTH - 1); const int ln = last ? l : l + 1;
            const float* modl = MOD + (size_t)l * 3 * 12288; const float* gl = a.norm_g + (size_t)l * 4 * DM;
            const float* modn = MOD + (size_t)ln * 3 * 12288; const float* gnn = a.norm_g + (size_t)ln * 4 * DM;
            rownorm_phase(a, F, false, (const bf16*)(a.ws + WS_T), modl + 5 * 2048, gl + 3 * DM, !last, gnn + 0, modn + 1 * 2048, modn + 0 * 2048);
            REP_END(10) SEAM(pb + 8);
        }
    }
#undef IN
#undef SEAM
#undef REP_BEGIN
#undef REP_END
}

#ifndef MK_ONE_LAUNCH
#define MK_ONE_LAUNCH 1
#endif
extern "C" void kernel_launch(void* const* d_in, const int* in_sizes, int n_in, void* d_out, int out_size, void* d_ws, size_t ws_size, hipStream_t stream) {
    static int grid = 0;
    if (grid == 0) {
        if (n_in != 21 || (size_t)out_size != OUT_END || ws_size < WS_END) { fprintf(stderr, "kernel_launch: unexpected shapes: n_in %d out %d ws %zu\n", n_in, out_size, ws_size); grid = -1; return; }
        int dev = 0, cus = 0, per_cu = 0;
        if (hipGetDevice(&dev) != hipSuccess || hipDeviceGetAttribute(&cus, hipDeviceAttributeMultiprocessorCount, dev) != hipSuccess) { grid = -1; return; }
        if (hipFuncSetAttribute((const void*)fwd, hipFuncAttributeMaxDynamicSharedMemorySize, LDS_BYTES) != hipSuccess) { fprintf(stderr, "kernel_launch: hipFuncSetAttribute failed\n"); grid = -1; return; }
        if (hipOccupancyMaxActiveBlocksPerMultiprocessor(&per_cu, (const void*)fwd, NTHR, LDS_BYTES) != hipSuccess || per_cu < 1) fprintf(stderr, "kernel_launch: occupancy query says %d\n", per_cu);
        (void)hipGetLastError();
        grid = cus;
    }
    if (grid < 0) return;
    (void)hipMemsetAsync((char*)d_ws + WS_CTL, 0, CTL_ZERO_BYTES, stream);
    Args a{};
    const float** ap = (const float**)&a;
    for (int i = 0; i < 21; ++i) ap[i] = (const float*)d_in[i];
    a.out = (float*)d_out; a.ws = (unsigned char*)d_ws;
#if MK_ONE_LAUNCH
    a.ph_lo = 0; a.ph_hi = PH_END;
    hipLaunchKernelGGL(fwd, dim3(grid), dim3(NTHR), LDS_BYTES, stream, a);
#else
    for (int p = 0; p < PH_END; ++p) { a.ph_lo = p; a.ph_hi = p + 1; hipLaunchKernelGGL(fwd, dim3(grid), dim3(NTHR), LDS_BYTES, stream, a); }
#endif
}
```

Baseline: 7.556 ms.

## Fuse LayerNorm stats into GEMM epilogue, bf16 HGRN outputs, prefetch attention chunks

Several unrelated changes land together. The input-projection epilogue now computes per-row partial sums and sums of squares for one segment and writes them to a new workspace buffer, so the later phase no longer re-reads the Z rows to get mean and variance. The HGRN forward and backward outputs are stored as bf16 instead of fp32, halving that traffic at some cost in precision. The latent-attention loop prefetches the next chunk's K/V and rope data into registers before the barrier. Weight conversion is batched three items at a time to overlap loads, the log epilogue switches to the hardware log2 intrinsic, and mixer unit order puts HGRN first.

```diff
diff --git a/kernel.hip b/kernel.hip
--- a/kernel.hip
+++ b/kernel.hip
@@ -174,6 +174,7 @@
 constexpr size_t WS_MOD = 1 * MiB;
 constexpr size_t WS_LB = 2 * MiB;
 constexpr size_t WS_ROPE = 2 * MiB + 65536;
+constexpr size_t WS_AST = 2 * MiB + 131072;
 constexpr size_t WS_WT = 4 * MiB;
 constexpr size_t WL_ELEMS = 78643200;
 constexpr size_t OFF_IN = 0, OFF_UP = 33554432, OFF_OUT = 39845888, OFF_FI = 44040192, OFF_FO = 67108864;
@@ -285,7 +286,7 @@
 
 struct EpiIn {
     static constexpr bool PERM = true, AFTER_DRAIN = false, HOOK = false; static constexpr int H1 = -1, H2 = -1, NST = 16;
-    bf16* Z; float* LOGF; const float* lbp  ; float* outK; float* outV;
+    bf16* Z; float* LOGF; const float* lbp  ; float* outK; float* outV; float* AST;
     template <int KIND>
     __device__ __forceinline__ void body(const f32x4 (&acc)[2][2][4][2], const pg8::Unit& u, int wr, int wc, int fr, int fq) const {
         const int row0 = u.pm * 256 + wr * 64 + fr, colt = u.pn * 256 + wc * 32 + 8 * fq;
@@ -296,6 +297,7 @@
             for (int m = 0; m < 4; ++m) {
                 const int row = row0 + ai * 128 + m * 16;
                 bf16* zrow = Z + (size_t)row * INW + colt;
+                float rs = 0.f, rq = 0.f;
 #pragma unroll
                 for (int bj = 0; bj < 2; ++bj) {
                     float v[8];
@@ -306,7 +308,7 @@
                         const float* lb = lbp + (seg - 6) * 4096 + (c2 & 1023);
                         float o[8];
 #pragma unroll
-                        for (int j = 0; j < 8; ++j) { const float b = lb[j]; o[j] = 1.4426950408889634f * logf(b + (1.0f - b) * sigmoidf_(v[j])); }
+                        for (int j = 0; j < 8; ++j) { const float b = lb[j]; o[j] = __builtin_amdgcn_logf(b + (1.0f - b) * sigmoidf_(v[j])); }
                         float* dst = LOGF + (size_t)row * 2048 + c2;
                         *(f32x4*)dst = (f32x4){o[0], o[1], o[2], o[3]}; *(f32x4*)(dst + 4) = (f32x4){o[4], o[5], o[6], o[7]};
                     } else {
@@ -314,9 +316,13 @@
                             if (row < NCTX) { float* dst = (seg == 3 ? outK : outV) + ((size_t)(row >> 8) * 1024 + (row & 255)) * 1024 + (colt + bj * 128 - (seg == 3 ? 3072 : 4096));
                                 *(f32x4*)dst = (f32x4){v[0], v[1], v[2], v[3]}; *(f32x4*)(dst + 4) = (f32x4){v[4], v[5], v[6], v[7]}; }
                         }
-                        if (KIND == 1) {
+                        if (KIND == 1 || KIND == 6) {
 #pragma unroll
                             for (int j = 0; j < 8; ++j) v[j] = gelu_tanh_(v[j]);
+                        }
+                        if (KIND == 6) {
+#pragma unroll
+                            for (int j = 0; j < 8; ++j) { rs += v[j]; rq += v[j] * v[j]; }
                         }
                         if (KIND == 2) {
 #pragma unroll
@@ -329,13 +335,18 @@
                         *(v4u*)(zrow + bj * 128) = pack8(v);
                     }
                 }
+                if (KIND == 6) {
+                    rs += __shfl_xor(rs, 16); rs += __shfl_xor(rs, 32); rq += __shfl_xor(rq, 16); rq += __shfl_xor(rq, 32);
+                    if (fq == 0) { float* d = AST + ((size_t)row * 16 + (u.pn & 3) * 4 + wc) * 2; d[0] = rs; d[1] = rq; }
+                }
                 asm volatile("" ::: "memory");
             }
     }
     __device__ __forceinline__ void operator()(const f32x4 (&acc)[2][2][4][2], const pg8::Unit& u, int wr, int wc, int fr, int fq) const {
         const int seg = u.pn >> 2;
         if (seg >= 10) body<3>(acc, u, wr, wc, fr, fq);
-        else if (seg == 0 || seg == 1) body<1>(acc, u, wr, wc, fr, fq);
+        else if (seg == 0) body<1>(acc, u, wr, wc, fr, fq);
+        else if (seg == 1) body<6>(acc, u, wr, wc, fr, fq);
         else if (seg == 5 || seg == 9) body<2>(acc, u, wr, wc, fr, fq);
         else if (seg == 3 || seg == 4) body<4>(acc, u, wr, wc, fr, fq);
         else if (seg == 6 || seg == 7) body<5>(acc, u, wr, wc, fr, fq);
@@ -426,11 +437,12 @@
     LAS unsigned char* lds; int tid, lane, wave, vcu, G;
 };
 
-__device__ __forceinline__ void cvt_item(const float* W, int N, int k0, int n0, bf16* dst, int dld, int drow0, int dcol0, LAS float* scr, int lane) {
-    const float* src = W + (size_t)(k0 + (lane >> 4)) * N + n0 + 4 * (lane & 15);
-    f32x4 v[16];
-#pragma unroll
-    for (int i = 0; i < 16; ++i) v[i] = *(const f32x4*)(src + (size_t)(4 * i) * N);
+struct CvtDesc { const float* src; int N; bf16* dst; int dld; };
+__device__ __forceinline__ void cvt_load(const CvtDesc& d, f32x4 (&v)[16]) {
+#pragma unroll
+    for (int i = 0; i < 16; ++i) v[i] = *(const f32x4*)(d.src + (size_t)(4 * i) * d.N);
+}
+__device__ __forceinline__ void cvt_finish(const CvtDesc& d, const f32x4 (&v)[16], LAS float* scr, int lane) {
 #pragma unroll
     for (int i = 0; i < 16; ++i) { LAS float* s = scr + (4 * i + (lane >> 4)) * 65 + 4 * (lane & 15); s[0] = v[i].x; s[1] = v[i].y; s[2] = v[i].z; s[3] = v[i].w; }
     asm volatile("s_waitcnt lgkmcnt(0)" ::: "memory");
@@ -438,32 +450,37 @@
 #pragma unroll
     for (int j = 0; j < 8; ++j) { const int n = (lane >> 3) + 8 * j; const LAS float* s = scr + (8 * c) * 65 + n;
         v4u o; o.x = pk2(s[0 * 65], s[1 * 65]); o.y = pk2(s[2 * 65], s[3 * 65]); o.z = pk2(s[4 * 65], s[5 * 65]); o.w = pk2(s[6 * 65], s[7 * 65]);
-        *(v4u*)(dst + (size_t)(drow0 + n) * dld + dcol0 + 8 * c) = o; }
+        *(v4u*)(d.dst + (size_t)n * d.dld + 8 * c) = o; }
     asm volatile("s_waitcnt lgkmcnt(0)" ::: "memory");
 }
 constexpr int IT_IN = 32 * 256, IT_UP = 16 * 32, IT_OUT = 32 * 32, IT_FI = 32 * 176, IT_FO = 88 * 32, IT_LAYER = IT_IN + 3 * IT_UP + IT_OUT + IT_FI + IT_FO;
-__device__ __forceinline__ void cvt_layer_item(const Args& a, int l, int r, LAS float* scr, int lane) {
+__device__ __forceinline__ CvtDesc cvt_desc(const Args& a, int l, int r, int lane) {
     bf16* wl = (bf16*)(a.ws + WS_WT) + (size_t)l * WL_ELEMS;
-    if (r < IT_IN) { const int kb = r / 256, nb = r % 256; cvt_item(a.w_in + (size_t)l * DM * INW, INW, 64 * kb, 64 * nb, wl + OFF_IN, DM, 64 * nb, 64 * kb, scr, lane); return; }
-    r -= IT_IN;
+    const float* W; int N, k0, n0, dld, drow0, dcol0; bf16* dst;
+    if (r < IT_IN) { const int kb = r / 256, nb = r % 256; W = a.w_in + (size_t)l * DM * INW; N = INW; k0 = 64 * kb; n0 = 64 * nb; dst = wl + OFF_IN; dld = DM; drow0 = n0; dcol0 = k0; }
+    else { r -= IT_IN;
     if (r < 3 * IT_UP) { const int br = r / IT_UP, q = r % IT_UP, kb = q / 32, nb = q % 32;
-        const float* w = (br == 0 ? a.w_up_a : (br == 1 ? a.w_up_b : a.w_up_c)) + (size_t)l * 1024 * DM;
-        cvt_item(w, DM, 64 * kb, 64 * nb, wl + OFF_UP, YW, 64 * nb, 1024 * br + 64 * kb, scr, lane); return; }
-    r -= 3 * IT_UP;
-    if (r < IT_OUT) { const int kb = r / 32, nb = r % 32; cvt_item(a.w_out + (size_t)l * DM * DM, DM, 64 * kb, 64 * nb, wl + OFF_OUT, DM, 64 * nb, 64 * kb, scr, lane); return; }
-    r -= IT_OUT;
-    if (r < IT_FI) { const int kb = r / 176, nb = r % 176; const int n0 = 64 * nb;
-        const int drow = (n0 < DFF) ? (256 * (n0 / 128) + (n0 % 128)) : (256 * ((n0 - DFF) / 128) + 128 + ((n0 - DFF) % 128));
-        cvt_item(a.w_fi + (size_t)l * DM * NFI, NFI, 64 * kb, n0, wl + OFF_FI, DM, drow, 64 * kb, scr, lane); return; }
-    r -= IT_FI;
-    { const int kb = r / 32, nb = r % 32; cvt_item(a.w_fo + (size_t)l * DFF * DM, DM, 64 * kb, 64 * nb, wl + OFF_FO, DFF, 64 * nb, 64 * kb, scr, lane); }
+        W = (br == 0 ? a.w_up_a : (br == 1 ? a.w_up_b : a.w_up_c)) + (size_t)l * 1024 * DM; N = DM; k0 = 64 * kb; n0 = 64 * nb; dst = wl + OFF_UP; dld = YW; drow0 = n0; dcol0 = 1024 * br + k0; }
+    else { r -= 3 * IT_UP;
+    if (r < IT_OUT) { const int kb = r / 32, nb = r % 32; W = a.w_out + (size_t)l * DM * DM; N = DM; k0 = 64 * kb; n0 = 64 * nb; dst = wl + OFF_OUT; dld = DM; drow0 = n0; dcol0 = k0; }
+    else { r -= IT_OUT;
+    if (r < IT_FI) { const int kb = r / 176, nb = r % 176; n0 = 64 * nb; k0 = 64 * kb; W = a.w_fi + (size_t)l * DM * NFI; N = NFI; dst = wl + OFF_FI; dld = DM;
+        drow0 = (n0 < DFF) ? (256 * (n0 / 128) + (n0 % 128)) : (256 * ((n0 - DFF) / 128) + 128 + ((n0 - DFF) % 128)); dcol0 = k0; }
+    else { r -= IT_FI; const int kb = r / 32, nb = r % 32; W = a.w_fo + (size_t)l * DFF * DM; N = DM; k0 = 64 * kb; n0 = 64 * nb; dst = wl + OFF_FO; dld = DFF; drow0 = n0; dcol0 = k0; } } } }
+    CvtDesc d; d.src = W + (size_t)(k0 + (lane >> 4)) * N + n0 + 4 * (lane & 15); d.N = N; d.dst = dst + (size_t)drow0 * dld + dcol0; d.dld = dld; return d;
+}
+__device__ __forceinline__ void cvt_three(const Args& a, int l, int r0, int rstep, LAS float* scr, int lane) {
+    const CvtDesc d0 = cvt_desc(a, l, r0, lane), d1 = cvt_desc(a, l, r0 + rstep, lane), d2 = cvt_desc(a, l, r0 + 2 * rstep, lane);
+    f32x4 v0[16], v1[16], v2[16];
+    cvt_load(d0, v0); cvt_load(d1, v1); cvt_load(d2, v2);
+    cvt_finish(d0, v0, scr, lane); cvt_finish(d1, v1, scr, lane); cvt_finish(d2, v2, scr, lane);
 }
 __device__ __forceinline__ void phase_prologue(const Args& a, const Ctx& F) {
     unsigned char* ws = a.ws;
     {
         LAS float* scr = (LAS float*)(F.lds + F.wave * 16640);
         const int gw = F.vcu * NWAVES + F.wave, NGW = F.G * NWAVES;
-        for (int it = gw; it < IT_LAYER; it += NGW) cvt_layer_item(a, 0, it, scr, F.lane);
+        for (int it = gw; it < IT_LAYER / 3; it += NGW) cvt_three(a, 0, it, IT_LAYER / 3, scr, F.lane);
     }
     __syncthreads();
     {
@@ -700,32 +717,44 @@
     AttnW W; attn_init(W);
     const LAS unsigned char* Ql = F.lds + LQ_OFF + qc * KP + 16 * h;
     const bf16x8 qdummy[8] = {};
+    f32x4 R[16];
+    const int jk0 = F.tid, jk1 = F.tid + NTHR;
+#define LAT_PREFETCH(cn) do { \
+        if ((cn) < 4) { \
+            _Pragma("unroll") for (int q = 0; q < 2; ++q) { const int job = q ? jk1 : jk0; const int key = job >> 3, half = (job >> 2) & 1, sp = job & 3; \
+                const int kr = r_start + 2 * (cn) + (key >> 6), kc = key & 63, pos = half ? kc : kr; \
+                const bf16* src = Z + (size_t)(NCTX + b * 1024 + kr * 64 + kc) * INW + 3072 + hd * 128 + 64 * half + 8 * sp; \
+                const float* rt = ROPE + 2 * (pos * 32 + 8 * sp); \
+                R[2 * q] = __builtin_bit_cast(f32x4, *(const v4u*)src); R[2 * q + 1] = __builtin_bit_cast(f32x4, *(const v4u*)(src + 32)); \
+                _Pragma("unroll") for (int j4 = 0; j4 < 4; ++j4) R[8 + 4 * q + j4] = *(const f32x4*)(rt + 4 * j4); } \
+            _Pragma("unroll") for (int q = 0; q < 4; ++q) { const int pc = F.tid + q * NTHR; const int key = pc >> 4, c16 = pc & 15; const int kr = r_start + 2 * (cn) + (key >> 6), kc = key & 63; \
+                R[4 + q] = __builtin_bit_cast(f32x4, *(const v4u*)(Z + (size_t)(NCTX + b * 1024 + kr * 64 + kc) * INW + 4096 + hd * 128 + 8 * c16)); } \
+        } else { \
+            _Pragma("unroll") for (int q = 0; q < 4; ++q) { const int pc = F.tid + q * NTHR; const int key = pc >> 4, c16 = pc & 15; \
+                const size_t off = ((size_t)(b * 4 + l) * 512 + 128 * ((cn) - 4) + key) * 1024 + hd * 128 + 8 * c16; \
+                R[4 * q] = *(const f32x4*)(a.cache_k + off); R[4 * q + 1] = *(const f32x4*)(a.cache_k + off + 4); R[4 * q + 2] = *(const f32x4*)(a.cache_v + off); R[4 * q + 3] = *(const f32x4*)(a.cache_v + off + 4); } \
+        } } while (0)
 #pragma unroll 1
     for (int chn = 0; chn < 8; ++chn) {
+        LAT_PREFETCH(chn);
         __syncthreads();
         if (chn < 4) {
-#pragma unroll 1
-            for (int job = F.tid; job < 1024; job += NTHR) {
-                const int key = job >> 3, half = (job >> 2) & 1, sp = job & 3;
-                const int kr = r_start + 2 * chn + (key >> 6), kc = key & 63, pos = half ? kc : kr;
-                const bf16* src = Z + (size_t)(NCTX + b * 1024 + kr * 64 + kc) * INW + 3072 + hd * 128 + 64 * half + 8 * sp;
-                const float* rt = ROPE + 2 * (pos * 32 + 8 * sp);
-                float x[8], y[8], lo[8], hi[8]; unpack8(*(const v4u*)src, x); unpack8(*(const v4u*)(src + 32), y);
-#pragma unroll
-                for (int j4 = 0; j4 < 4; ++j4) { const f32x4 cssn = *(const f32x4*)(rt + 4 * j4);
+#pragma unroll
+            for (int q = 0; q < 2; ++q) { const int job = q ? jk1 : jk0; const int key = job >> 3, half = (job >> 2) & 1, sp = job & 3;
+                float x[8], y[8], lo[8], hi[8]; unpack8(__builtin_bit_cast(v4u, R[2 * q]), x); unpack8(__builtin_bit_cast(v4u, R[2 * q + 1]), y);
+#pragma unroll
+                for (int j4 = 0; j4 < 4; ++j4) { const f32x4 cssn = R[8 + 4 * q + j4];
                     lo[2 * j4] = x[2 * j4] * cssn.x - y[2 * j4] * cssn.y; hi[2 * j4] = y[2 * j4] * cssn.x + x[2 * j4] * cssn.y;
                     lo[2 * j4 + 1] = x[2 * j4 + 1] * cssn.z - y[2 * j4 + 1] * cssn.w; hi[2 * j4 + 1] = y[2 * j4 + 1] * cssn.z + x[2 * j4 + 1] * cssn.w; }
                 LAS unsigned char* d = F.lds + LK_OFF + key * KP + 2 * (64 * half + 8 * sp);
-                *(LAS v4u*)d = pack8(lo); *(LAS v4u*)(d + 64) = pack8(hi);
-            }
-#pragma unroll 2
-            for (int p = F.tid; p < 2048; p += NTHR) { const int key = p >> 4, c16 = p & 15; const int kr = r_start + 2 * chn + (key >> 6), kc = key & 63;
-                *(LAS v4u*)(F.lds + LV_OFF + key * VP + 16 * c16) = *(const v4u*)(Z + (size_t)(NCTX + b * 1024 + kr * 64 + kc) * INW + 4096 + hd * 128 + 8 * c16); }
+                *(LAS v4u*)d = pack8(lo); *(LAS v4u*)(d + 64) = pack8(hi); }
+#pragma unroll
+            for (int q = 0; q < 4; ++q) { const int pc = F.tid + q * NTHR; const int key = pc >> 4, c16 = pc & 15;
+                *(LAS v4u*)(F.lds + LV_OFF + key * VP + 16 * c16) = __builtin_bit_cast(v4u, R[4 + q]); }
         } else {
-#pragma unroll 2
-            for (int p = F.tid; p < 2048; p += NTHR) { const int key = p >> 4, c16 = p & 15;
-                const size_t off = ((size_t)(b * 4 + l) * 512 + 128 * (chn - 4) + key) * 1024 + hd * 128 + 8 * c16;
-                const f32x4 k0 = *(const f32x4*)(a.cache_k + off), k1 = *(const f32x4*)(a.cache_k + off + 4), v0 = *(const f32x4*)(a.cache_v + off), v1 = *(const f32x4*)(a.cache_v + off + 4);
+#pragma unroll
+            for (int q = 0; q < 4; ++q) { const int pc = F.tid + q * NTHR; const int key = pc >> 4, c16 = pc & 15;
+                const f32x4 k0 = R[4 * q], k1 = R[4 * q + 1], v0 = R[4 * q + 2], v1 = R[4 * q + 3];
                 v4u kw, vw; kw.x = cvtpk(k0.x, k0.y); kw.y = cvtpk(k0.z, k0.w); kw.z = cvtpk(k1.x, k1.y); kw.w = cvtpk(k1.z, k1.w);
                 vw.x = cvtpk(v0.x, v0.y); vw.y = cvtpk(v0.z, v0.w); vw.z = cvtpk(v1.x, v1.y); vw.w = cvtpk(v1.z, v1.w);
                 *(LAS v4u*)(F.lds + LK_OFF + key * KP + 16 * c16) = kw; *(LAS v4u*)(F.lds + LV_OFF + key * VP + 16 * c16) = vw; }
@@ -738,6 +767,7 @@
             attn_tile<0, true>(W, qdummy, Ql, Kl, Vl, 32 * kt, F.lane, nullptr, 0, 0);
         }
     }
+#undef LAT_PREFETCH
     __syncthreads();
     LAS float* ML = (LAS float*)F.lds; LAS float* OB = (LAS float*)(F.lds + 4096);
     ML[(F.wave * 2 + 0) * 64 + F.lane] = W.m; ML[(F.wave * 2 + 1) * 64 + F.lane] = W.l;
@@ -779,17 +809,13 @@
     const bf16* Z = (const bf16*)(a.ws + WS_Z); bf16* Y = (bf16*)(a.ws + WS_Y);
     LAS float* st = (LAS float*)(F.lds + AST_OFF);
     __syncthreads();
-#pragma unroll 4
-    for (int i = 0; i < 16; ++i) {
-        const int s = 16 * F.wave + i;
-        const bf16* rp = Z + (size_t)(m0 + s) * INW + 1024 + 16 * F.lane;
-        float x0[8], x1[8]; unpack8(*(const v4u*)rp, x0); unpack8(*(const v4u*)(rp + 8), x1);
+    if (F.tid < 128) {
+        const float* ap = (const float*)(a.ws + WS_AST) + (size_t)(m0 + F.tid) * 32;
         float sm = 0.f, sq = 0.f;
 #pragma unroll
-        for (int j = 0; j < 8; ++j) { sm += x0[j] + x1[j]; sq += x0[j] * x0[j] + x1[j] * x1[j]; }
-        sm = wave_sum(sm); sq = wave_sum(sq);
+        for (int q = 0; q < 8; ++q) { const f32x4 v = *(const f32x4*)(ap + 4 * q); sm += v.x + v.z; sq += v.y + v.w; }
         const float mean = sm * (1.0f / 1024.0f), var = fmaxf(sq * (1.0f / 1024.0f) - mean * mean, 0.f);
-        if (F.lane == 0) { st[s] = mean; st[128 + s] = 1.0f / sqrtf(var + EPS); }
+        st[F.tid] = mean; st[128 + F.tid] = 1.0f / sqrtf(var + EPS);
     }
     {
         const int t = F.tid >> 2, s0 = 32 * (F.tid & 3);
@@ -884,7 +910,7 @@
         for (int j4 = 0; j4 < 4; ++j4) *(LAS f32x4*)(buf + HG_G + 4 * (d0 + 4 * j4)) = (f32x4){__builtin_amdgcn_exp2f(bl[4 * j4]), __builtin_amdgcn_exp2f(bl[4 * j4 + 1]), __builtin_amdgcn_exp2f(bl[4 * j4 + 2]), __builtin_amdgcn_exp2f(bl[4 * j4 + 3])};
     }
 }
-__device__ __forceinline__ void hg_mstep(f32x16 (&S)[4], const LAS unsigned char* buf, int lane_, int w4, float* Og, int c, int n, int dir, int mbase, int hd) {
+__device__ __forceinline__ void hg_mstep(f32x16 (&S)[4], const LAS unsigned char* buf, int lane_, int w4, bf16* Og, int c, int n, int dir, int mbase, int hd) {
     int lane = lane_; asm volatile("" : "+v"(lane));
     const int r = lane & 31, h = lane >> 5, g = (lane >> 4) & 1, q4 = (lane & 15) >> 2, p4 = lane & 3;
     f32x16 X0;
@@ -931,10 +957,10 @@
     }
     {
         const int tb = 32 * c + 4 * h; const int p0 = dir ? (n - 1 - tb) : tb, stp = dir ? -1024 : 1024;
-        float* ob = Og + (size_t)mbase * 1024 + hd * 128 + 32 * w4;
+        bf16* ob = Og + (size_t)mbase * 1024 + hd * 128 + 32 * w4;
         const int o0 = p0 * 1024 + r;
 #pragma unroll
-        for (int i = 0; i < 16; ++i) ob[o0 + ((i & 3) + 8 * (i >> 2)) * stp] = O0[i];
+        for (int i = 0; i < 16; ++i) ob[o0 + ((i & 3) + 8 * (i >> 2)) * stp] = (bf16)(cvtpk(O0[i], 0.f) & 0xffffu);
     }
 }
 __device__ __forceinline__ void unitHgrn(const Args& a, const Ctx& F, int l, bool lat, int b, int hd) {
@@ -992,7 +1018,7 @@
                         for (int i = 0; i < 16; ++i) S[dt][i] = sp[(32 * dt + (i & 3) + 8 * (i >> 2)) * 128 + h512];
                 }
             }
-            hg_mstep(S, base + (g & 1) * HG_BUF, lane, w4, (float*)(a.ws + (dir ? WS_OB : WS_OF)), c, n, dir, mbase, hd);
+            hg_mstep(S, base + (g & 1) * HG_BUF, lane, w4, (bf16*)(a.ws + (dir ? WS_OB : WS_OF)), c, n, dir, mbase, hd);
             asm volatile("s_waitcnt lgkmcnt(0)" ::: "memory"); __builtin_amdgcn_s_barrier(); asm volatile("" ::: "memory");
         }
         if (!lat) {
@@ -1005,14 +1031,15 @@
     }
     __syncthreads();
     {
-        const float* OFp = (const float*)(a.ws + WS_OF); const float* OBp = (const float*)(a.ws + WS_OB);
+        const bf16* OFp = (const bf16*)(a.ws + WS_OF); const bf16* OBp = (const bf16*)(a.ws + WS_OB);
         const int e16 = 16 * (F.tid & 7);
         for (int t0 = 0; t0 < n; t0 += 64) {
             const size_t m = (size_t)(mbase + t0 + (F.tid >> 3));
             float o[16]; float ss = 0.f;
 #pragma unroll
-            for (int j = 0; j < 4; ++j) { const f32x4 p = *((const f32x4*)(OFp + m * 1024 + hd * 128 + e16) + j), qv = *((const f32x4*)(OBp + m * 1024 + hd * 128 + e16) + j);
-                const f32x4 sv = p + qv; o[4 * j] = sv.x; o[4 * j + 1] = sv.y; o[4 * j + 2] = sv.z; o[4 * j + 3] = sv.w; ss += (sv.x * sv.x + sv.y * sv.y) + (sv.z * sv.z + sv.w * sv.w); }
+            for (int j = 0; j < 2; ++j) { float pf[8], pb[8]; unpack8(*((const v4u*)(OFp + m * 1024 + hd * 128 + e16) + j), pf); unpack8(*((const v4u*)(OBp + m * 1024 + hd * 128 + e16) + j), pb);
+#pragma unroll
+                for (int q = 0; q < 8; ++q) { const float sv = pf[q] + pb[q]; o[8 * j + q] = sv; ss += sv * sv; } }
             ss += __shfl_xor(ss, 1); ss += __shfl_xor(ss, 2); ss += __shfl_xor(ss, 4);
             const float rn = 1.0f / sqrtf(ss * (1.0f / 128.0f) + EPS);
             float g0[8], g1[8];
@@ -1058,16 +1085,16 @@
             if (pos == 2) {
                 const Args& a = *args_ptr(); const Ctx F = make_ctx();
                 LAS float* scr = (LAS float*)(F.lds + F.wave * 16640);
-                for (int k = 0; k < 3; ++k) cvt_layer_item(a, l + 1, trip * 24 + k * 8 + F.wave, scr, F.lane);
+                cvt_three(a, l + 1, trip * 24 + F.wave, 8, scr, F.lane);
                 continue;
             }
             u = 2 * trip + pos;
             if (u >= NU_M1 - NU_HL) continue;
         } else if (u >= NU_M1 - NU_HL) break;
+        if (u < NU_HC) { for (int rr = 0; rr < (PROBE_UT == 2 ? 2 : 1); ++rr) { const Args& a = *args_ptr(); const Ctx F = make_ctx(); unitHgrn(a, F, l, false, u >> 3, u & 7); } continue; }
+        u -= NU_HC;
         if (u < NU_AL) { for (int rr = 0; rr < (PROBE_UT == 1 ? 2 : 1); ++rr) { const Args& a = *args_ptr(); const Ctx F = make_ctx(); unitAttnLat(a, F, l, u); } continue; }
         u -= NU_AL;
-        if (u < NU_HC) { for (int rr = 0; rr < (PROBE_UT == 2 ? 2 : 1); ++rr) { const Args& a = *args_ptr(); const Ctx F = make_ctx(); unitHgrn(a, F, l, false, u >> 3, u & 7); } continue; }
-        u -= NU_HC;
         if (u < NU_AC) { for (int rr = 0; rr < (PROBE_UT == 3 ? 2 : 1); ++rr) { const Args& a = *args_ptr(); const Ctx F = make_ctx(); unitAttnCtx(a, F, u); } continue; }
         u -= NU_AC;
         for (int rr = 0; rr < (PROBE_UT == 4 ? 2 : 1); ++rr) { const Args& a = *args_ptr(); const Ctx F = make_ctx(); unitA(a, F, l, u); }
@@ -1106,7 +1133,7 @@
         if (PM(2) && IN(pb + 0)) { REP_BEGIN(2)
             const Args& a = *args_ptr(); const Ctx F = make_ctx(); unsigned char* ws = a.ws; const bf16* wl = (const bf16*)(ws + WS_WT) + (size_t)l * WL_ELEMS;
             pg8::Gemm g{(const bf16*)(ws + WS_H), wl + OFF_IN, MTOK, INW, DM, DM, DM, 0}; pg8::StaticOrder S; S.init(MTOK, INW, F.G, (int)blockIdx.x);
-            EpiIn E{(bf16*)(ws + WS_Z), (float*)(ws + WS_LOGF), (const float*)(ws + WS_LB) + l * 1024, a.out + OUT_K + (size_t)l * 262144, a.out + OUT_V + (size_t)l * 262144};
+            EpiIn E{(bf16*)(ws + WS_Z), (float*)(ws + WS_LOGF), (const float*)(ws + WS_LB) + l * 1024, a.out + OUT_K + (size_t)l * 262144, a.out + OUT_V + (size_t)l * 262144, (float*)(ws + WS_AST)};
             pg8::gemm_phase<EpiIn, pg8::StaticOrder, true, true>(F.lds, g, S, E);
             REP_END(2) SEAM(pb + 0);
         }
```

New measurement: 7.404 ms. 2.0% less time.
